# Kernel tuning notes

Measured on AMD Instinct MI355X. Metric: run time of the kernel, lower is better.

Reference implementation:

```python
"""Streaming hybrid encoder trunk: one inference step for two request groups sharing weights.

Each layer: x + W_out( concat_groups( branch_out * silu(gate) ) ) with a single pre-RMSNorm and a
single combined input projection whose columns are partitioned among two parallel head groups:
  group A: differential attention (4 heads, qk head dim 64, value dim 128) with ALiBi and the
           block-causal chunk mask (CHUNK = 64);
  group B: HGRN2 gated linear recurrence (4 heads, 128x128 state per head) in chunkwise form with
           exact per-frame causality.
A final RMSNorm follows the stack.

Inputs:
  x_prompt  (BATCH, SEQ, D_MODEL)            first SEQ frames of BATCH new streams (positions 0..SEQ-1)
  x_sample  (DEC_BATCH, DEC_SEQ, D_MODEL)    next frames of DEC_BATCH running streams
  cache_k   (DEPTH, DEC_BATCH, PAST_LEN, ATTN_HEADS, 2*ATTN_HEAD_DIM)  keys [k1|k2] of the past frames
  cache_v   (DEPTH, DEC_BATCH, PAST_LEN, ATTN_HEADS, 2*ATTN_HEAD_DIM)  values of the past frames
  state_h   (DEPTH, DEC_BATCH, REC_HEADS, REC_KEY_DIM, REC_VAL_DIM)   HGRN2 recurrent state
  weights: norm_g (DEPTH,D_MODEL), w_in (DEPTH,D_MODEL,PROJ_WIDTH), lambda_qk (DEPTH,4,ATTN_HEAD_DIM),
           subln_g (DEPTH,2*ATTN_HEAD_DIM), rec_lb (DEPTH+1,REC_HEADS*REC_KEY_DIM),
           rec_norm_g (DEPTH,REC_VAL_DIM), w_out (DEPTH,D_MIX,D_MODEL), final_g (D_MODEL,)

Output tuple:
  y_prompt        (BATCH, SEQ, D_MODEL)
  y_sample        (DEC_BATCH, DEC_SEQ, D_MODEL)
  new_k_prompt    (DEPTH, BATCH, SEQ, ATTN_HEADS, 2*ATTN_HEAD_DIM)
  new_v_prompt    (DEPTH, BATCH, SEQ, ATTN_HEADS, 2*ATTN_HEAD_DIM)
  new_h_prompt    (DEPTH, BATCH, REC_HEADS, REC_KEY_DIM, REC_VAL_DIM)
  new_k_sample    (DEPTH, DEC_BATCH, DEC_SEQ, ATTN_HEADS, 2*ATTN_HEAD_DIM)
  new_v_sample    (DEPTH, DEC_BATCH, DEC_SEQ, ATTN_HEADS, 2*ATTN_HEAD_DIM)
  new_h_sample    (DEPTH, DEC_BATCH, REC_HEADS, REC_KEY_DIM, REC_VAL_DIM)
"""
import math
import jax
import jax.numpy as jnp
from jax import lax

D_MODEL = 1024
BATCH = 2
SEQ = 16384
DEPTH = 1
DEC_BATCH = 8
DEC_SEQ = 64
PAST_LEN = 1024

CHUNK = 64
ATTN_HEADS = 4
ATTN_HEAD_DIM = D_MODEL // 16
D_ATTN_QK = ATTN_HEADS * 2 * ATTN_HEAD_DIM
D_ATTN = ATTN_HEADS * 2 * ATTN_HEAD_DIM
REC_HEADS = 4
REC_KEY_DIM = D_MODEL // 8
REC_VAL_DIM = D_MODEL // 8
D_REC_K = REC_HEADS * REC_KEY_DIM
D_REC = REC_HEADS * REC_VAL_DIM
D_MIX = D_ATTN + D_REC
SPLIT_SIZES = (D_ATTN_QK, D_ATTN_QK, D_ATTN, D_ATTN, D_REC_K, D_REC_K, D_REC, D_REC)
PROJ_WIDTH = 2 * D_ATTN_QK + 2 * D_ATTN + 2 * D_REC_K + 2 * D_REC
Q_BLOCK = 128
EPS = 1e-6
ATTN_SCALE = ATTN_HEAD_DIM ** -0.5


def _rmsnorm(x, g):
    xf = x.astype(jnp.float32)
    y = xf * lax.rsqrt(jnp.mean(xf * xf, axis=-1, keepdims=True) + EPS)
    return (y * g.astype(jnp.float32)).astype(x.dtype)


def _project(xn, w):
    u = xn @ w
    parts, start = [], 0
    for size in SPLIT_SIZES:
        parts.append(u[..., start:start + size])
        start += size
    return parts


def _attn_heads(qa, ka, va):
    b, s = qa.shape[:2]
    q = qa.reshape(b, s, ATTN_HEADS, 2, ATTN_HEAD_DIM)
    k = ka.reshape(b, s, ATTN_HEADS, 2, ATTN_HEAD_DIM)
    v = va.reshape(b, s, ATTN_HEADS, 2 * ATTN_HEAD_DIM)
    return q, k, v


def _diff_attend(q, k, v, q_pos, k_pos, lam, slopes):
    scores = jnp.einsum('bqhmd,bkhmd->bhmqk', q, k).astype(jnp.float32) * ATTN_SCALE
    dist = jnp.abs(q_pos[:, None] - k_pos[None, :]).astype(jnp.float32)
    bias = -slopes[:, None, None, None] * dist
    visible = (k_pos[None, :] // CHUNK) <= (q_pos[:, None] // CHUNK)
    scores = jnp.where(visible, scores + bias, -jnp.inf)
    p = jax.nn.softmax(scores, axis=-1)
    a = p[:, :, 0] - lam * p[:, :, 1]
    return jnp.einsum('bhqk,bkhe->bqhe', a.astype(v.dtype), v)


def _diff_attn_blocked(q, k, v, lam, slopes):
    b, s = q.shape[:2]
    nblk = s // Q_BLOCK
    qb = jnp.moveaxis(q.reshape(b, nblk, Q_BLOCK, ATTN_HEADS, 2, ATTN_HEAD_DIM), 1, 0)
    k_pos = jnp.arange(s, dtype=jnp.int32)
    q_pos = k_pos.reshape(nblk, Q_BLOCK)

    def one_block(args):
        q_blk, qp = args
        return _diff_attend(q_blk, k, v, qp, k_pos, lam, slopes)

    out = lax.map(one_block, (qb, q_pos))
    return jnp.moveaxis(out, 0, 1).reshape(b, s, ATTN_HEADS, 2 * ATTN_HEAD_DIM)


def _rec_inputs(qr, fr, ir, lb):
    b, s = qr.shape[:2]
    f32 = jnp.float32

    def heads(t, d):
        return jnp.swapaxes(t.reshape(b, s, REC_HEADS, d), 1, 2)

    fpre = fr.astype(f32)
    log_f = jnp.logaddexp(jnp.log(lb), jnp.log1p(-lb) + jax.nn.log_sigmoid(fpre))
    key = (1.0 - lb) * jax.nn.sigmoid(-fpre)
    q = jax.nn.silu(qr.astype(f32))
    return heads(q, REC_KEY_DIM), heads(key, REC_KEY_DIM), heads(log_f, REC_KEY_DIM), heads(ir.astype(f32), REC_VAL_DIM)


def _rec_chunk(state, q, k, log_f, v):
    c = q.shape[2]
    cum = jnp.cumsum(log_f, axis=2)
    causal = jnp.tril(jnp.ones((c, c), dtype=bool))
    diff = cum[:, :, :, None, :] - cum[:, :, None, :, :]
    decay = jnp.exp(jnp.where(causal[None, None, :, :, None], diff, -jnp.inf))
    scores = jnp.einsum('bhtsd,bhsd->bhts', decay * q[:, :, :, None, :], k)
    o = jnp.einsum('bhts,bhsv->bhtv', scores, v) + jnp.einsum('bhtd,bhdv->bhtv', q * jnp.exp(cum), state)
    last = cum[:, :, -1:, :]
    new_state = jnp.exp(last[:, :, 0, :, None]) * state + jnp.einsum('bhsd,bhsv->bhdv', k * jnp.exp(last - cum), v)
    return new_state, o


def _rec_scan(q, k, log_f, v):
    b, h, s, _ = q.shape
    nc = s // CHUNK

    def chunks(t):
        return jnp.moveaxis(t.reshape(b, h, nc, CHUNK, t.shape[-1]), 2, 0)

    s0 = jnp.zeros((b, h, REC_KEY_DIM, REC_VAL_DIM), jnp.float32)

    def step(state, inp):
        return _rec_chunk(state, *inp)

    s_fin, o = lax.scan(step, s0, (chunks(q), chunks(k), chunks(log_f), chunks(v)))
    return s_fin, jnp.moveaxis(o, 0, 2).reshape(b, h, s, REC_VAL_DIM)


def _merge(oa, orec, za, zr, sub_g, rec_g, lam_init, w_out_l):
    b, s = za.shape[:2]
    oa = _rmsnorm(oa, sub_g) * (1.0 - lam_init)
    orec = _rmsnorm(jnp.swapaxes(orec, 1, 2), rec_g)
    mix = jnp.concatenate([
        oa.reshape(b, s, D_ATTN) * jax.nn.silu(za),
        orec.reshape(b, s, D_REC).astype(za.dtype) * jax.nn.silu(zr)], axis=-1)
    return mix @ w_out_l


def setup_inputs(seed: int = 0) -> dict:
    key = jax.random.key(seed)
    ks = jax.random.split(key, 13)
    nrm = jax.random.normal
    f32 = jnp.float32
    return {
        'x_prompt': nrm(ks[0], (BATCH, SEQ, D_MODEL), f32),
        'x_sample': nrm(ks[1], (DEC_BATCH, DEC_SEQ, D_MODEL), f32),
        'cache_k': nrm(ks[2], (DEPTH, DEC_BATCH, PAST_LEN, ATTN_HEADS, 2 * ATTN_HEAD_DIM), f32),
        'cache_v': nrm(ks[3], (DEPTH, DEC_BATCH, PAST_LEN, ATTN_HEADS, 2 * ATTN_HEAD_DIM), f32),
        'state_h': 0.5 * nrm(ks[4], (DEPTH, DEC_BATCH, REC_HEADS, REC_KEY_DIM, REC_VAL_DIM), f32),
        'norm_g': 1.0 + 0.02 * nrm(ks[5], (DEPTH, D_MODEL), f32),
        'w_in': nrm(ks[6], (DEPTH, D_MODEL, PROJ_WIDTH), f32) * D_MODEL ** -0.5,
        'lambda_qk': 0.1 * nrm(ks[7], (DEPTH, 4, ATTN_HEAD_DIM), f32),
        'subln_g': 1.0 + 0.02 * nrm(ks[8], (DEPTH, 2 * ATTN_HEAD_DIM), f32),
        'rec_lb': 0.1 * nrm(ks[9], (DEPTH + 1, D_REC_K), f32),
        'rec_norm_g': 1.0 + 0.02 * nrm(ks[10], (DEPTH, REC_VAL_DIM), f32),
        'w_out': nrm(ks[11], (DEPTH, D_MIX, D_MODEL), f32) * D_MIX ** -0.5,
        'final_g': 1.0 + 0.02 * nrm(ks[12], (D_MODEL,), f32),
    }


def reference(x_prompt, x_sample, cache_k, cache_v, state_h, norm_g, w_in, lambda_qk, subln_g, rec_lb, rec_norm_g, w_out, final_g):
    f32 = jnp.float32
    slopes = jnp.exp2(-8.0 * jnp.arange(1, ATTN_HEADS + 1, dtype=f32) / ATTN_HEADS)
    lb_all = jnp.cumsum(jax.nn.softmax(rec_lb.astype(f32), axis=0), axis=0)
    bp, sp = x_prompt.shape[:2]
    bs, ts = x_sample.shape[:2]
    past = cache_k.shape[2]
    hp, hs = x_prompt, x_sample
    kp_l, vp_l, sp_l, ks_l, vs_l, ss_l = [], [], [], [], [], []
    for l in range(DEPTH):
        lam_init = 0.8 - 0.6 * math.exp(-0.3 * l)
        lq = lambda_qk[l].astype(f32)
        lam = jnp.exp(jnp.sum(lq[0] * lq[1])) - jnp.exp(jnp.sum(lq[2] * lq[3])) + lam_init
        lb = lb_all[l]

        qa, ka, va, za, qr, fr, ir, zr = _project(_rmsnorm(hp, norm_g[l]), w_in[l])
        q, k, v = _attn_heads(qa, ka, va)
        oa = _diff_attn_blocked(q, k, v, lam, slopes)
        rq, rk, rlf, rv = _rec_inputs(qr, fr, ir, lb)
        h_p, orec = _rec_scan(rq, rk, rlf, rv)
        hp = hp + _merge(oa, orec, za, zr, subln_g[l], rec_norm_g[l], lam_init, w_out[l])
        kp_l.append(k.reshape(bp, sp, ATTN_HEADS, 2 * ATTN_HEAD_DIM))
        vp_l.append(v)
        sp_l.append(h_p)

        qa, ka, va, za, qr, fr, ir, zr = _project(_rmsnorm(hs, norm_g[l]), w_in[l])
        q, k, v = _attn_heads(qa, ka, va)
        k_all = jnp.concatenate([cache_k[l].reshape(bs, past, ATTN_HEADS, 2, ATTN_HEAD_DIM).astype(k.dtype), k], axis=1)
        v_all = jnp.concatenate([cache_v[l].astype(v.dtype), v], axis=1)
        q_pos = past + jnp.arange(ts, dtype=jnp.int32)
        k_pos = jnp.arange(past + ts, dtype=jnp.int32)
        oa = _diff_attend(q, k_all, v_all, q_pos, k_pos, lam, slopes)
        rq, rk, rlf, rv = _rec_inputs(qr, fr, ir, lb)
        h_s, orec = _rec_chunk(state_h[l].astype(f32), rq, rk, rlf, rv)
        hs = hs + _merge(oa, orec, za, zr, subln_g[l], rec_norm_g[l], lam_init, w_out[l])
        ks_l.append(k.reshape(bs, ts, ATTN_HEADS, 2 * ATTN_HEAD_DIM))
        vs_l.append(v)
        ss_l.append(h_s)

    y_prompt = _rmsnorm(hp, final_g)
    y_sample = _rmsnorm(hs, final_g)
    new_k_prompt = jnp.stack(kp_l, axis=0)
    new_v_prompt = jnp.stack(vp_l, axis=0)
    new_h_prompt = jnp.stack(sp_l, axis=0)
    new_k_sample = jnp.stack(ks_l, axis=0)
    new_v_sample = jnp.stack(vs_l, axis=0)
    new_h_sample = jnp.stack(ss_l, axis=0)
    return (y_prompt, y_sample, new_k_prompt, new_v_prompt, new_h_prompt, new_k_sample, new_v_sample, new_h_sample)
```

## Files before the change

### kernel.hip

```cpp
#include <hip/hip_runtime.h>
#include <hip/hip_cooperative_groups.h>
#include <cstdio>
namespace cg = cooperative_groups;

#define DI __device__ __forceinline__
typedef unsigned short u16;
using bf16x8 = __attribute__((ext_vector_type(8))) short;
using s16x4  = __attribute__((ext_vector_type(4))) short;
using f32x16 = __attribute__((ext_vector_type(16))) float;
using f32x4  = __attribute__((ext_vector_type(4))) float;
using f32x2  = __attribute__((ext_vector_type(2))) float;
using u32x4  = __attribute__((ext_vector_type(4))) unsigned;
using u32x2  = __attribute__((ext_vector_type(2))) unsigned;
typedef __bf16 bf2_t __attribute__((ext_vector_type(2)));

#define MFMA(a, b, c) __builtin_amdgcn_mfma_f32_32x32x16_bf16((a), (b), (c), 0, 0, 0)

static constexpr int NTOK = 33280;
static constexpr int NPTOK = 32768;
static constexpr int KVROWS = 32768 + 8 * 1088;
static constexpr int NITEM = 2080;
static constexpr size_t OFF_Y = 0;
static constexpr size_t OFF_NKP = 34078720;
static constexpr size_t OFF_NVP = 50855936;
static constexpr size_t OFF_NHP = 67633152;
static constexpr size_t OFF_NKS = 67764224;
static constexpr size_t OFF_NVS = 68026368;
static constexpr size_t OFF_NHS = 68288512;

struct Params {
  const float *x_prompt, *x_sample, *cache_k, *cache_v, *state_h, *norm_g, *w_in, *lambda_qk, *subln_g, *rec_lb, *rec_norm_g, *w_out, *final_g;
  float* out;
  u16 *WinT, *WoutT, *Xn, *Qb, *Kall, *Vall, *Za, *Qr, *Ir, *Zr, *Mix, *SbufT;
  float *Fr, *Abuf, *NQ;
  int* counter;
  int phase_lo, phase_hi, rep_mask, pad_;
};

DI unsigned pack2(float a, float b) { f32x2 v = {a, b}; bf2_t r = __builtin_convertvector(v, bf2_t); return __builtin_bit_cast(unsigned, r); }
DI u16 f2bf(float a) { return (u16)(pack2(a, 0.f) & 0xffffu); }
DI float bflo(unsigned u) { return __uint_as_float(u << 16); }
DI float bfhi(unsigned u) { return __uint_as_float(u & 0xffff0000u); }
DI int crow(int e, int h) { return (e & 3) + 8 * (e >> 2) + 4 * h; }
DI float wave_sum(float v) {
#pragma unroll
  for (int o = 32; o >= 1; o >>= 1) v += __shfl_xor(v, o);
  return v;
}
DI float silu_f(float v) { return v / (1.f + __expf(-v)); }
DI s16x4 tr_read(const char* p) {
  return __builtin_amdgcn_ds_read_tr16_b64_v4i16((__attribute__((address_space(3))) s16x4*)(p));
}
DI bf16x8 tr_frag(const char* p0, int stride4) {
  s16x4 lo = tr_read(p0), hi = tr_read(p0 + stride4);
  return __builtin_shufflevector(lo, hi, 0, 1, 2, 3, 4, 5, 6, 7);
}
DI bf16x8 pack8(const f32x16& x, int s) {
  u32x4 p;
  p[0] = pack2(x[8 * s + 0], x[8 * s + 1]);
  p[1] = pack2(x[8 * s + 2], x[8 * s + 3]);
  p[2] = pack2(x[8 * s + 4], x[8 * s + 5]);
  p[3] = pack2(x[8 * s + 6], x[8 * s + 7]);
  return __builtin_bit_cast(bf16x8, p);
}
DI f32x16 zero16() { f32x16 z; for (int i = 0; i < 16; ++i) z[i] = 0.f; return z; }

DI void phase0(const Params& p, char* smem) {
  const int tid = threadIdx.x, lane = tid & 63, w = tid >> 6;
  constexpr int NT_W1 = 16 * 64, NT_W2 = 16 * 16, NT_ROW = NTOK / 8, NT_CACHE = 2048;
  constexpr int total = NT_W1 + NT_W2 + NT_ROW + NT_CACHE;
  float (*tile)[65] = (float (*)[65])smem;
  if (blockIdx.x == 0 && tid == 0) *p.counter = 0;
  for (int it = blockIdx.x; it < total; it += gridDim.x) {
    if (it < NT_W1 + NT_W2) {
      const float* src; u16* dst; int N, kt, nt;
      if (it < NT_W1) { src = p.w_in; dst = p.WinT; N = 4096; kt = it >> 6; nt = it & 63; }
      else { int j = it - NT_W1; src = p.w_out; dst = p.WoutT; N = 1024; kt = j >> 4; nt = j & 15; }
      const int c = tid & 63, r0 = tid >> 6;
      for (int i = 0; i < 16; ++i) { int r = r0 + 4 * i; tile[r][c] = src[(size_t)(kt * 64 + r) * N + nt * 64 + c]; }
      __syncthreads();
      if (it < NT_W1) {
        for (int i = 0; i < 16; ++i) { int r = r0 + 4 * i; dst[(size_t)(nt * 64 + r) * 1024 + kt * 64 + c] = f2bf(tile[c][r]); }
      } else {
        for (int i = 0; i < 16; ++i) {
          const int r = r0 + 4 * i, n = nt * 64 + r, k = kt * 64 + c;
          dst[((size_t)((n >> 5) * 64 + (k >> 4)) * 64 + ((k >> 3) & 1) * 32 + (n & 31)) * 8 + (k & 7)] = f2bf(tile[c][r]);
        }
      }
      __syncthreads();
    } else if (it < NT_W1 + NT_W2 + NT_ROW) {
      const int row0 = (it - NT_W1 - NT_W2) * 8 + w * 2;
      f32x4 v[2][4]; float ss[2] = {0.f, 0.f};
#pragma unroll
      for (int rr = 0; rr < 2; ++rr) {
        const int row = row0 + rr;
        const float* src = row < NPTOK ? p.x_prompt + (size_t)row * 1024 : p.x_sample + (size_t)(row - NPTOK) * 1024;
#pragma unroll
        for (int i = 0; i < 4; ++i) v[rr][i] = *(const f32x4*)(src + i * 256 + lane * 4);
      }
#pragma unroll
      for (int rr = 0; rr < 2; ++rr) {
#pragma unroll
        for (int i = 0; i < 4; ++i) ss[rr] += v[rr][i][0] * v[rr][i][0] + v[rr][i][1] * v[rr][i][1] + v[rr][i][2] * v[rr][i][2] + v[rr][i][3] * v[rr][i][3];
        ss[rr] = wave_sum(ss[rr]);
      }
#pragma unroll
      for (int rr = 0; rr < 2; ++rr) {
        const float sc = rsqrtf(ss[rr] * (1.f / 1024.f) + 1e-6f);
#pragma unroll
        for (int i = 0; i < 4; ++i) {
          f32x4 g = *(const f32x4*)(p.norm_g + i * 256 + lane * 4);
          u32x2 o; o[0] = pack2(v[rr][i][0] * sc * g[0], v[rr][i][1] * sc * g[1]); o[1] = pack2(v[rr][i][2] * sc * g[2], v[rr][i][3] * sc * g[3]);
          *(u32x2*)(p.Xn + (size_t)(row0 + rr) * 1024 + i * 256 + lane * 4) = o;
        }
      }
    } else {
      const int task0 = (it - NT_W1 - NT_W2 - NT_ROW) * 8 + w * 2;
      f32x4 a[2], b[2];
#pragma unroll
      for (int rr = 0; rr < 2; ++rr) {
        const int task = task0 + rr, which = task >> 13, r8 = task & 8191;
        const float* src = (which ? p.cache_v : p.cache_k) + (size_t)r8 * 512 + lane * 8;
        a[rr] = *(const f32x4*)src; b[rr] = *(const f32x4*)(src + 4);
      }
#pragma unroll
      for (int rr = 0; rr < 2; ++rr) {
        const int task = task0 + rr, which = task >> 13, r8 = task & 8191;
        u16* dst = (which ? p.Vall : p.Kall) + (size_t)(NPTOK + (r8 >> 10) * 1088 + (r8 & 1023)) * 512 + lane * 8;
        u32x4 o; o[0] = pack2(a[rr][0], a[rr][1]); o[1] = pack2(a[rr][2], a[rr][3]); o[2] = pack2(b[rr][0], b[rr][1]); o[3] = pack2(b[rr][2], b[rr][3]);
        *(u32x4*)dst = o;
      }
    }
  }
}

#define G_LOAD(RA, RB, KT_)                                                                                        \
  {                                                                                                                 \
    _Pragma("unroll") for (int i_ = 0; i_ < 4; ++i_) RA[i_] = *(const u32x4*)(ap + (size_t)i_ * 64 * K + (KT_) * 32); \
    _Pragma("unroll") for (int i_ = 0; i_ < 2; ++i_) RB[i_] = *(const u32x4*)(bp + (size_t)i_ * 64 * K + (KT_) * 32); \
  }
#define G_WRITE(RA, RB, BUF_)                                                                                      \
  {                                                                                                                 \
    _Pragma("unroll") for (int i_ = 0; i_ < 4; ++i_) *(u32x4*)(wbase + (BUF_) * 30720 + i_ * 64 * 80) = RA[i_];          \
    _Pragma("unroll") for (int i_ = 0; i_ < 2; ++i_) *(u32x4*)(wbase + (BUF_) * 30720 + 20480 + i_ * 64 * 80) = RB[i_];  \
  }
#define G_COMPUTE(BUF_)                                                                                            \
  {                                                                                                                 \
    const char* as_ = smem + (BUF_) * 30720 + (wm * 128 + r) * 80 + h * 16;                                         \
    const char* bs_ = smem + (BUF_) * 30720 + 20480 + (wn * 64 + r) * 80 + h * 16;                                  \
    _Pragma("unroll") for (int s_ = 0; s_ < 2; ++s_) {                                                              \
      const bf16x8 b0_ = *(const bf16x8*)(bs_ + s_ * 32), b1_ = *(const bf16x8*)(bs_ + 32 * 80 + s_ * 32);          \
      _Pragma("unroll") for (int i_ = 0; i_ < 4; ++i_) {                                                            \
        const bf16x8 a_ = *(const bf16x8*)(as_ + i_ * 32 * 80 + s_ * 32);                                           \
        acc[i_][0] = MFMA(a_, b0_, acc[i_][0]);                                                                     \
        acc[i_][1] = MFMA(a_, b1_, acc[i_][1]);                                                                     \
      }                                                                                                             \
    }                                                                                                               \
  }
DI void gemm256(const u16* __restrict__ A, const u16* __restrict__ BT, int K, int m0, int n0, char* smem, int tid, f32x16 (&acc)[4][2]) {
  const int lane = tid & 63, w = tid >> 6, r = lane & 31, h = lane >> 5;
  const int wm = w >> 1, wn = w & 1;
#pragma unroll
  for (int i = 0; i < 4; ++i) { acc[i][0] = zero16(); acc[i][1] = zero16(); }
  u32x4 ra0[4], rb0[2], ra1[4], rb1[2];
  const int KT = K >> 5;
  const u16* ap = A + (size_t)(m0 + (tid >> 2)) * K + (tid & 3) * 8;
  const u16* bp = BT + (size_t)(n0 + (tid >> 2)) * K + (tid & 3) * 8;
  char* wbase = smem + (tid >> 2) * 80 + (tid & 3) * 16;
  G_LOAD(ra0, rb0, 0);
  G_LOAD(ra1, rb1, 1);
  G_WRITE(ra0, rb0, 0);
  __syncthreads();
  for (int kt = 0; kt < KT; kt += 2) {
    { const int k2 = kt + 2 < KT ? kt + 2 : KT - 1; G_LOAD(ra0, rb0, k2); }
    __builtin_amdgcn_sched_barrier(0);
    G_COMPUTE(0);
    __builtin_amdgcn_sched_barrier(0);
    G_WRITE(ra1, rb1, 1);
    __syncthreads();
    { const int k3 = kt + 3 < KT ? kt + 3 : KT - 1; G_LOAD(ra1, rb1, k3); }
    __builtin_amdgcn_sched_barrier(0);
    G_COMPUTE(1);
    __builtin_amdgcn_sched_barrier(0);
    G_WRITE(ra0, rb0, 0);
    __syncthreads();
  }
}
struct TileMap {
  int MT, NT, C, NG, NST, st, lb, lin;
  bool xcd;
  DI TileMap(int mt_, int nt_) : MT(mt_), NT(nt_) {
    const int nb = gridDim.x >> 3;
    C = nb >> 3;
    xcd = (gridDim.x & 63) == 0 && C > 0 && (NT % C) == 0;
    NG = xcd ? NT / C : 1;
    NST = ((MT + 7) >> 3) * NG;
    st = blockIdx.x & 7; lb = blockIdx.x >> 3; lin = blockIdx.x;
  }
  DI bool next(int& mt, int& nt) {
    if (!xcd) {
      if (lin >= MT * NT) return false;
      mt = lin / NT; nt = lin - mt * NT; lin += gridDim.x; return true;
    }
    while (st < NST) {
      const int mg = st / NG, ng = st - mg * NG;
      mt = mg * 8 + lb / C; nt = ng * C + lb % C;
      st += 8;
      if (mt < MT) return true;
    }
    return false;
  }
};
DI void stage_half(const f32x16 (&acc)[4][2], float* cs, int half, int wm, int wn, int r, int h) {
  if (wm == half) {
#pragma unroll
    for (int i = 0; i < 4; ++i)
#pragma unroll
      for (int j = 0; j < 2; ++j)
#pragma unroll
        for (int e = 0; e < 16; ++e) cs[(i * 32 + crow(e, h)) * 132 + wn * 64 + j * 32 + r] = acc[i][j][e];
  }
}

DI void phase1(const Params& p, char* smem) {
  const int tid = threadIdx.x, lane = tid & 63, w = tid >> 6, r = lane & 31, h = lane >> 5;
  const int wm = w >> 1, wn = w & 1;
  constexpr int MT = NTOK / 256, NT = 32;
  TileMap tm(MT, NT);
  int mt, nt;
  while (tm.next(mt, nt)) {
    const int m0 = mt * 256, n0 = nt * 128;
    f32x16 acc[4][2];
    gemm256(p.Xn, p.WinT, 1024, m0, n0, smem, tid, acc);
    const int sec = n0 >> 9;
    const bool samp = m0 >= NPTOK;
    float* cs = (float*)smem;
    const int c0 = (tid & 15) * 8, rb = tid >> 4;
    const int csc = (n0 & 511) + c0;
#pragma unroll 1
    for (int half = 0; half < 2; ++half) {
      stage_half(acc, cs, half, wm, wn, r, h);
      __syncthreads();
#pragma unroll 2
      for (int ps = 0; ps < 8; ++ps) {
        const int row = rb + 16 * ps;
        const int t = m0 + half * 128 + row;
        f32x4 va = *(const f32x4*)(cs + row * 132 + c0), vb = *(const f32x4*)(cs + row * 132 + c0 + 4);
        const size_t o512 = (size_t)t * 512 + csc;
        if (sec == 5) { __builtin_nontemporal_store(va, (f32x4*)(p.Fr + o512)); __builtin_nontemporal_store(vb, (f32x4*)(p.Fr + o512 + 4)); }
        else {
          u16* dst;
          if (sec == 0) {
            const float qs = 0.125f * 1.44269504089f;
            va *= qs; vb *= qs; dst = p.Qb + o512;
          } else if (sec == 1 || sec == 2) {
            size_t kvr; float* od;
            if (!samp) { kvr = t; od = p.out + (sec == 1 ? OFF_NKP : OFF_NVP) + o512; }
            else { const int ts = t - NPTOK; kvr = NPTOK + (ts >> 6) * 1088 + 1024 + (ts & 63); od = p.out + (sec == 1 ? OFF_NKS : OFF_NVS) + (size_t)ts * 512 + csc; }
            __builtin_nontemporal_store(va, (f32x4*)od); __builtin_nontemporal_store(vb, (f32x4*)(od + 4));
            dst = (sec == 1 ? p.Kall : p.Vall) + kvr * 512 + csc;
          } else if (sec == 6) { dst = p.Ir + o512; }
          else {
#pragma unroll
            for (int i = 0; i < 4; ++i) { va[i] = silu_f(va[i]); vb[i] = silu_f(vb[i]); }
            dst = (sec == 3 ? p.Za : (sec == 4 ? p.Qr : p.Zr)) + o512;
          }
          u32x4 o; o[0] = pack2(va[0], va[1]); o[1] = pack2(va[2], va[3]); o[2] = pack2(vb[0], vb[1]); o[3] = pack2(vb[2], vb[3]);
          __builtin_nontemporal_store(o, (u32x4*)dst);
        }
      }
      __syncthreads();
    }
  }
}

DI void rec_pre(const Params& p, int tid, int I, float* totS, float (&cum)[32], float (&key)[32], float& lastv) {
  const int d = tid & 127, half = tid >> 7;
  const int hd = I & 3, t0 = (I >> 2) * 64;
  const float r0 = p.rec_lb[hd * 128 + d], r1 = p.rec_lb[512 + hd * 128 + d];
  const float lb = 1.f / (1.f + __expf(r1 - r0));
  const float* fp = p.Fr + (size_t)(t0 + half * 32) * 512 + hd * 128 + d;
  float run = 0.f;
#pragma unroll
  for (int i = 0; i < 32; ++i) {
    float x = fp[(size_t)i * 512];
    x = fminf(fmaxf(x, -30.f), 30.f);
    const float e = __expf(-x), sg = 1.f / (1.f + e);
    run += __logf(lb + (1.f - lb) * sg);
    cum[i] = run; key[i] = (1.f - lb) * e * sg;
  }
  totS[tid] = run;
  __syncthreads();
  const float tot0 = totS[d], tot1 = totS[128 + d];
  if (half) {
#pragma unroll
    for (int i = 0; i < 32; ++i) cum[i] += tot0;
  }
  lastv = tot0 + tot1;
}

DI void phase2(const Params& p, char* smem, u16* BbufT) {
  const int tid = threadIdx.x, lane = tid & 63, w = tid >> 6, r = lane & 31, h = lane >> 5;
  const int q = (lane & 15) >> 2, pp = lane & 3, blk = (lane >> 4) & 1;
  const int d = tid & 127, half = tid >> 7;
  char* KdI = smem; char* VrI = smem + 17408; float* totS = (float*)(smem + 60000);
  for (int I = blockIdx.x; I < NITEM; I += gridDim.x) {
    const int hd = I & 3, t0 = (I >> 2) * 64;
    if (I < 2048) {
      const int token = tid & 63, which = tid >> 6;
      const u16* src = (which < 2 ? p.Qb : p.Kall) + (size_t)(t0 + token) * 512 + hd * 128 + (which & 1) * 64;
      float ss = 0.f;
#pragma unroll
      for (int c = 0; c < 8; ++c) {
        const u32x4 v = *(const u32x4*)(src + c * 8);
#pragma unroll
        for (int i = 0; i < 4; ++i) { const float lo = bflo(v[i]), hi = bfhi(v[i]); ss += lo * lo + hi * hi; }
      }
#pragma unroll
      for (int o = 32; o >= 1; o >>= 1) ss = fmaxf(ss, __shfl_xor(ss, o));
      if (lane == 0) p.NQ[I * 4 + which] = sqrtf(ss);
    }
    float cum[32], key[32], lastv;
    rec_pre(p, tid, I, totS, cum, key, lastv);
#pragma unroll
    for (int i = 0; i < 32; ++i) {
      const int t = half * 32 + i;
      *(u16*)(KdI + t * 272 + d * 2) = f2bf(key[i] * __expf(lastv - cum[i]));
    }
#pragma unroll
    for (int i = 0; i < 4; ++i) {
      const int ch = tid + 256 * i, row = ch >> 4, cc = ch & 15;
      *(u32x4*)(VrI + row * 272 + cc * 16) = *(const u32x4*)(p.Ir + (size_t)(t0 + row) * 512 + hd * 128 + cc * 8);
    }
    if (half) p.Abuf[I * 128 + d] = __expf(lastv);
    __syncthreads();
    f32x16 acc[4];
#pragma unroll
    for (int ct = 0; ct < 4; ++ct) acc[ct] = zero16();
#pragma unroll
    for (int ks = 0; ks < 4; ++ks) {
      const int rowoff = (16 * ks + 8 * h + q) * 272 + 32 * blk + 8 * pp;
      bf16x8 a = tr_frag(VrI + rowoff + 64 * w, 4 * 272);
#pragma unroll
      for (int ct = 0; ct < 4; ++ct) {
        bf16x8 b = tr_frag(KdI + rowoff + 64 * ct, 4 * 272);
        acc[ct] = MFMA(a, b, acc[ct]);
      }
    }
    u16* ob = BbufT + (size_t)I * 16384;
#pragma unroll
    for (int ct = 0; ct < 4; ++ct)
#pragma unroll
      for (int e = 0; e < 16; ++e) ob[(32 * w + crow(e, h)) * 128 + 32 * ct + r] = f2bf(acc[ct][e]);
    __syncthreads();
  }
}

DI void phase3(const Params& p, const u16* BbufT) {
  const int tid = threadIdx.x;
  for (int it = blockIdx.x; it < 512 + 1024; it += gridDim.x) {
    if (it < 512) {
      const int bh = it >> 6, b = bh >> 2, hd = bh & 3;
      const int e1 = (it & 63) * 256 + tid, v = e1 >> 7, d = e1 & 127;
      float sx = 0.f;
      const size_t eo = (size_t)v * 128 + d;
      const int I0 = (b * 256) * 4 + hd;
      const float* ap = p.Abuf + (size_t)I0 * 128 + d;
      const u16* bp = BbufT + (size_t)I0 * 16384 + eo;
      u16* sp = p.SbufT + (size_t)I0 * 16384 + eo;
#pragma unroll 16
      for (int c = 0; c < 256; ++c) {
        const float a = ap[(size_t)c * 4 * 128];
        const float bv = bflo(bp[(size_t)c * 4 * 16384]);
        sp[(size_t)c * 4 * 16384] = f2bf(sx);
        sx = a * sx + bv;
      }
      p.out[OFF_NHP + (size_t)(b * 4 + hd) * 16384 + d * 128 + v] = sx;
    } else {
      const int j = it - 512;
      const int sh = j >> 5, bs = sh >> 2, hd = sh & 3;
      const int e2 = (j & 31) * 256 + tid, v = e2 >> 6, d2 = (e2 & 63) * 2;
      const int I = (512 + bs) * 4 + hd;
      const float* sh0 = p.state_h + (size_t)(bs * 4 + hd) * 16384;
      float sx = sh0[d2 * 128 + v], sy = sh0[(d2 + 1) * 128 + v];
      const size_t eo = (size_t)v * 128 + d2;
      const f32x2 a = *(const f32x2*)(p.Abuf + I * 128 + d2);
      const unsigned bw = *(const unsigned*)(BbufT + (size_t)I * 16384 + eo);
      *(unsigned*)(p.SbufT + (size_t)I * 16384 + eo) = pack2(sx, sy);
      sx = a[0] * sx + bflo(bw); sy = a[1] * sy + bfhi(bw);
      float* oh = p.out + OFF_NHS + (size_t)(bs * 4 + hd) * 16384;
      oh[d2 * 128 + v] = sx; oh[(d2 + 1) * 128 + v] = sy;
    }
  }
}

DI void r3_item(const Params& p, char* smem, int tid, int I) {
  const int lane = tid & 63, w = tid >> 6, r = lane & 31, h = lane >> 5;
  const int q = (lane & 15) >> 2, pp = lane & 3, blk = (lane >> 4) & 1;
  const int d = tid & 127, half = tid >> 7;
  char* QdI = smem; char* KdI = smem + 17408; char* VrI = smem + 34816;
  float* totS = (float*)(smem + 60000); float* ssS = (float*)(smem + 62048);
  const int hd = I & 3, t0 = (I >> 2) * 64;
  {
    float cum[32], key[32], lastv;
    rec_pre(p, tid, I, totS, cum, key, lastv);
    const u16* qp = p.Qr + (size_t)(t0 + half * 32) * 512 + hd * 128 + d;
#pragma unroll
    for (int i = 0; i < 32; ++i) {
      const int t = half * 32 + i;
      const float qv = bflo(qp[(size_t)i * 512]);
      *(u16*)(QdI + t * 272 + d * 2) = f2bf(qv * __expf(cum[i]));
      *(u16*)(KdI + t * 272 + d * 2) = f2bf(key[i] * __expf(-cum[i]));
    }
  }
#pragma unroll
  for (int i = 0; i < 4; ++i) {
    const int ch = tid + 256 * i, row = ch >> 4, cc = ch & 15;
    *(u32x4*)(VrI + row * 272 + cc * 16) = *(const u32x4*)(p.Ir + (size_t)(t0 + row) * 512 + hd * 128 + cc * 8);
  }
  __syncthreads();
  const int tt = w & 1, vh = w >> 1;
  bf16x8 qf[8];
#pragma unroll
  for (int ks = 0; ks < 8; ++ks) qf[ks] = *(const bf16x8*)(QdI + (32 * tt + r) * 272 + ks * 32 + h * 16);
  f32x16 sc[2]; sc[0] = zero16(); sc[1] = zero16();
#pragma unroll
  for (int ks = 0; ks < 8; ++ks) {
    bf16x8 a0 = *(const bf16x8*)(KdI + r * 272 + ks * 32 + h * 16);
    sc[0] = MFMA(a0, qf[ks], sc[0]);
  }
  if (tt == 1) {
#pragma unroll
    for (int ks = 0; ks < 8; ++ks) {
      bf16x8 a1 = *(const bf16x8*)(KdI + (32 + r) * 272 + ks * 32 + h * 16);
      sc[1] = MFMA(a1, qf[ks], sc[1]);
    }
  }
#pragma unroll
  for (int e = 0; e < 16; ++e) {
    const bool keep = crow(e, h) <= r;
    if (tt == 0) { if (!keep) sc[0][e] = 0.f; }
    else { if (!keep) sc[1][e] = 0.f; }
  }
  bf16x8 pf[4];
  pf[0] = pack8(sc[0], 0); pf[1] = pack8(sc[0], 1); pf[2] = pack8(sc[1], 0); pf[3] = pack8(sc[1], 1);
  f32x16 o[2]; o[0] = zero16(); o[1] = zero16();
  const u16* sp = p.SbufT + (size_t)I * 16384;
#pragma unroll
  for (int vi = 0; vi < 2; ++vi) {
    const int vt = 2 * vh + vi;
#pragma unroll
    for (int k4 = 0; k4 < 4; ++k4) {
      if (k4 < 2 || tt == 1) {
        bf16x8 a = tr_frag(VrI + (16 * k4 + 4 * h + q) * 272 + (32 * vt + 16 * blk) * 2 + 8 * pp, 8 * 272);
        o[vi] = MFMA(a, pf[k4], o[vi]);
      }
    }
#pragma unroll
    for (int ks = 0; ks < 8; ++ks) {
      bf16x8 a = *(const bf16x8*)(sp + (size_t)(32 * vt + r) * 128 + ks * 16 + h * 8);
      o[vi] = MFMA(a, qf[ks], o[vi]);
    }
  }
  float ss = 0.f;
#pragma unroll
  for (int vi = 0; vi < 2; ++vi)
#pragma unroll
    for (int e = 0; e < 16; ++e) ss += o[vi][e] * o[vi][e];
  ss += __shfl_xor(ss, 32);
  if (h == 0) ssS[w * 32 + r] = ss;
  __syncthreads();
  const float tot = ssS[tt * 32 + r] + ssS[(tt + 2) * 32 + r];
  const float rs = rsqrtf(tot * (1.f / 128.f) + 1e-6f);
  const int tok = t0 + 32 * tt + r;
#pragma unroll
  for (int vi = 0; vi < 2; ++vi)
#pragma unroll
    for (int g = 0; g < 4; ++g) {
      const int v = 32 * (2 * vh + vi) + 8 * g + 4 * h;
      const f32x4 gg = *(const f32x4*)(p.rec_norm_g + v);
      const u32x2 z = *(const u32x2*)(p.Zr + (size_t)tok * 512 + hd * 128 + v);
      u32x2 ov;
      ov[0] = pack2(o[vi][4 * g + 0] * rs * gg[0] * bflo(z[0]), o[vi][4 * g + 1] * rs * gg[1] * bfhi(z[0]));
      ov[1] = pack2(o[vi][4 * g + 2] * rs * gg[2] * bflo(z[1]), o[vi][4 * g + 3] * rs * gg[3] * bfhi(z[1]));
      *(u32x2*)(p.Mix + (size_t)tok * 1024 + 512 + hd * 128 + v) = ov;
    }
  __syncthreads();
}

template <bool DIAG>
DI void attn_tile_a(const char* ks, const bf16x8 (&qf)[4], f32x16 (&O)[4], bf16x8 (&pf)[4], float& mrun, float& lsum, float sl2, float qrel,
                    int m, int r, int h2) {
  f32x16 S[2];
#pragma unroll
  for (int st = 0; st < 2; ++st) {
    S[st] = zero16();
#pragma unroll
    for (int s = 0; s < 4; ++s) {
      bf16x8 a = *(const bf16x8*)(ks + (32 * st + r) * 272 + m * 128 + s * 32 + h2 * 16);
      S[st] = MFMA(a, qf[s], S[st]);
    }
  }
  float mx = -1e30f;
#pragma unroll
  for (int st = 0; st < 2; ++st)
#pragma unroll
    for (int e = 0; e < 16; ++e) {
      const float cst = (float)(32 * st + (e & 3) + 8 * (e >> 2));
      float sv;
      if (DIAG) sv = fmaf(-sl2, fabsf(qrel - cst), S[st][e]);
      else sv = fmaf(sl2, cst, S[st][e]);
      S[st][e] = sv; mx = fmaxf(mx, sv);
    }
  const float L = DIAG ? 0.f : -sl2 * qrel;
  mx += L;
  mx = fmaxf(mx, __shfl_xor(mx, 32));
  if (__builtin_amdgcn_ballot_w64(mx > mrun + 6.f) != 0) {
    const float mnew = fmaxf(mrun, mx);
    const float alpha = __builtin_amdgcn_exp2f(mrun - mnew);
    mrun = mnew; lsum *= alpha;
#pragma unroll
    for (int vt = 0; vt < 4; ++vt)
#pragma unroll
      for (int e = 0; e < 16; ++e) O[vt][e] *= alpha;
  }
  const float off = L - mrun;
  float rs = 0.f;
#pragma unroll
  for (int st = 0; st < 2; ++st)
#pragma unroll
    for (int e = 0; e < 16; ++e) { const float pv = __builtin_amdgcn_exp2f(S[st][e] + off); S[st][e] = pv; rs += pv; }
  lsum += rs;
  pf[0] = pack8(S[0], 0); pf[1] = pack8(S[0], 1); pf[2] = pack8(S[1], 0); pf[3] = pack8(S[1], 1);
}
template <bool DIAG>
DI void attn_tile_f(const char* ks, const bf16x8 (&qf)[4], bf16x8 (&pf)[4], float& lsum, float sl2, float qrel, float mref, int m, int r, int h2) {
  f32x16 S[2];
  const float offL = -sl2 * qrel - mref;
#pragma unroll
  for (int st = 0; st < 2; ++st) {
#pragma unroll
    for (int e = 0; e < 16; ++e) {
      const float cst = (float)(32 * st + (e & 3) + 8 * (e >> 2));
      S[st][e] = DIAG ? (-sl2 * fabsf(qrel - cst) - mref) : fmaf(sl2, cst, offL);
    }
#pragma unroll
    for (int s = 0; s < 4; ++s) {
      bf16x8 a = *(const bf16x8*)(ks + (32 * st + r) * 272 + m * 128 + s * 32 + h2 * 16);
      S[st] = MFMA(a, qf[s], S[st]);
    }
  }
  float rs = 0.f;
#pragma unroll
  for (int st = 0; st < 2; ++st)
#pragma unroll
    for (int e = 0; e < 16; ++e) { const float pv = __builtin_amdgcn_exp2f(S[st][e]); S[st][e] = pv; rs += pv; }
  lsum += rs;
  pf[0] = pack8(S[0], 0); pf[1] = pack8(S[0], 1); pf[2] = pack8(S[1], 0); pf[3] = pack8(S[1], 1);
}
DI void attn_tile_b(const char* vs, const bf16x8 (&pf)[4], f32x16 (&O)[4], int h2, int q, int pp, int blk) {
  const char* vb = vs + (4 * h2 + q) * 320 + 32 * blk + 8 * pp;
  bf16x8 a0[4], a1[4];
#pragma unroll
  for (int vt = 0; vt < 4; ++vt) a0[vt] = tr_frag(vb + 64 * vt, 8 * 320);
  __builtin_amdgcn_sched_barrier(0);
#pragma unroll
  for (int vt = 0; vt < 4; ++vt) a1[vt] = tr_frag(vb + 16 * 320 + 64 * vt, 8 * 320);
#pragma unroll
  for (int vt = 0; vt < 4; ++vt) O[vt] = MFMA(a0[vt], pf[0], O[vt]);
  __builtin_amdgcn_sched_barrier(0);
#pragma unroll
  for (int vt = 0; vt < 4; ++vt) a0[vt] = tr_frag(vb + 32 * 320 + 64 * vt, 8 * 320);
#pragma unroll
  for (int vt = 0; vt < 4; ++vt) O[vt] = MFMA(a1[vt], pf[1], O[vt]);
  __builtin_amdgcn_sched_barrier(0);
#pragma unroll
  for (int vt = 0; vt < 4; ++vt) a1[vt] = tr_frag(vb + 48 * 320 + 64 * vt, 8 * 320);
#pragma unroll
  for (int vt = 0; vt < 4; ++vt) O[vt] = MFMA(a0[vt], pf[2], O[vt]);
  __builtin_amdgcn_sched_barrier(0);
#pragma unroll
  for (int vt = 0; vt < 4; ++vt) O[vt] = MFMA(a1[vt], pf[3], O[vt]);
}

DI void attn_item(const Params& p, char* smem, int tid, int tq0, int qpos0, int kvbase, int ntb, int hd, float lam, bool can_skip) {
  const int lane = tid & 63, w = tid >> 6, r = lane & 31, h2 = lane >> 5;
  const int q = (lane & 15) >> 2, pp = lane & 3, blk = (lane >> 4) & 1;
  const int qh = w & 1, m = w >> 1;
  const float sl2 = exp2f(-2.f * (float)(hd + 1)) * 1.44269504089f;
  const int qtok = tq0 + 32 * qh + r;
  const float qposf = (float)(qpos0 + 32 * qh + r);
  int kt0w = 0, kt0b = 0;
  bool fast = false; float kn_w = 0.f;
  if (can_skip) {
    float qnv[2], knv[2];
    const int I0 = (tq0 >> 6) * 4 + hd;
    const int crk = kvbase >> 6;
    int k0[2];
#pragma unroll
    for (int mm = 0; mm < 2; ++mm) {
      const float QN = p.NQ[I0 * 4 + mm];
      float KN = 0.f;
      for (int c = lane; c < ntb; c += 64) KN = fmaxf(KN, p.NQ[((crk + c) * 4 + hd) * 4 + 2 + mm]);
#pragma unroll
      for (int o = 32; o >= 1; o >>= 1) KN = fmaxf(KN, __shfl_xor(KN, o));
      qnv[mm] = QN; knv[mm] = KN;
      const float D = (2.02f * QN * KN + 66.f) / sl2;
      const float f = ((float)(qpos0 - 63) - D) * (1.f / 64.f);
      k0[mm] = f < 0.f ? 0 : (int)f + 1;
    }
    kt0w = m ? k0[1] : k0[0];
    kt0b = k0[0] < k0[1] ? k0[0] : k0[1];
    kn_w = m ? knv[1] : knv[0];
    fast = 2.02f * (m ? qnv[1] : qnv[0]) * kn_w < 60.f;
  }
  bf16x8 qf[4];
#pragma unroll
  for (int s = 0; s < 4; ++s) qf[s] = *(const bf16x8*)(p.Qb + (size_t)qtok * 512 + hd * 128 + m * 64 + 16 * s + 8 * h2);
  float mref = 0.f;
  if (fast) {
    float qq = 0.f;
#pragma unroll
    for (int s = 0; s < 4; ++s) {
      const u32x4 u = __builtin_bit_cast(u32x4, qf[s]);
#pragma unroll
      for (int i = 0; i < 4; ++i) { const float lo = bflo(u[i]), hi = bfhi(u[i]); qq += lo * lo + hi * hi; }
    }
    qq += __shfl_xor(qq, 32);
    mref = sqrtf(qq) * kn_w * 1.01f + 0.5f;
  }
  f32x16 O[4];
#pragma unroll
  for (int vt = 0; vt < 4; ++vt) O[vt] = zero16();
  float mrun = -1e30f, lsum = 0.f;
  u32x4 rk[4], rv[4];
  const int lrow = tid >> 4, lcc = tid & 15;
  const size_t gofs = (size_t)(kvbase + lrow) * 512 + hd * 128 + lcc * 8;
  const u16* kp = p.Kall + gofs;
  const u16* vp = p.Vall + gofs;
  char* kw = smem + lrow * 272 + lcc * 16;
  char* vw = smem + 17408 + lrow * 320 + lcc * 16;
  const int nit = ntb - kt0b;
  {
    const size_t go = (size_t)(fast ? kt0b : ntb - 1) * 64 * 512;
#pragma unroll
    for (int i = 0; i < 4; ++i) { rk[i] = *(const u32x4*)(kp + go + (size_t)i * 16 * 512); rv[i] = *(const u32x4*)(vp + go + (size_t)i * 16 * 512); }
#pragma unroll
    for (int i = 0; i < 4; ++i) { *(u32x4*)(kw + i * 16 * 272) = rk[i]; *(u32x4*)(vw + i * 16 * 320) = rv[i]; }
    const int k1 = fast ? (kt0b + 1 < ntb ? kt0b + 1 : ntb - 1) : (ntb - 2 > kt0b ? ntb - 2 : kt0b);
    const size_t g1 = (size_t)k1 * 64 * 512;
#pragma unroll
    for (int i = 0; i < 4; ++i) { rk[i] = *(const u32x4*)(kp + g1 + (size_t)i * 16 * 512); rv[i] = *(const u32x4*)(vp + g1 + (size_t)i * 16 * 512); }
  }
  __syncthreads();
  if (fast) {
    for (int it = 0; it < nit; ++it) {
      const int kt = kt0b + it;
      const bool active = kt >= kt0w;
      const char* ks = smem + (it & 1) * 37888;
      char* wb = kw + ((it + 1) & 1) * 37888;
      char* wbv = vw + ((it + 1) & 1) * 37888;
  #pragma unroll
      for (int i = 0; i < 4; ++i) { *(u32x4*)(wb + i * 16 * 272) = rk[i]; *(u32x4*)(wbv + i * 16 * 320) = rv[i]; }
      {
        const int k2 = kt + 2 < ntb ? kt + 2 : ntb - 1;
        const size_t g2 = (size_t)k2 * 64 * 512;
  #pragma unroll
        for (int i = 0; i < 4; ++i) { rk[i] = *(const u32x4*)(kp + g2 + (size_t)i * 16 * 512); rv[i] = *(const u32x4*)(vp + g2 + (size_t)i * 16 * 512); }
      }
      __builtin_amdgcn_sched_barrier(0);
      if (active) {
        bf16x8 pf[4];
        const float qrel = qposf - (float)(kt * 64 + 4 * h2);
        if (it == nit - 1) attn_tile_f<true>(ks, qf, pf, lsum, sl2, qrel, mref, m, r, h2);
        else attn_tile_f<false>(ks, qf, pf, lsum, sl2, qrel, mref, m, r, h2);
        attn_tile_b(ks + 17408, pf, O, h2, q, pp, blk);
      }
      __syncthreads();
    }
  } else {
    for (int it = 0; it < nit; ++it) {
      const int kt = ntb - 1 - it;
      const bool active = kt >= kt0w;
      const char* ks = smem + (it & 1) * 37888;
      char* wb = kw + ((it + 1) & 1) * 37888;
      char* wbv = vw + ((it + 1) & 1) * 37888;
  #pragma unroll
      for (int i = 0; i < 4; ++i) { *(u32x4*)(wb + i * 16 * 272) = rk[i]; *(u32x4*)(wbv + i * 16 * 320) = rv[i]; }
      {
        const int k2 = kt - 2 > kt0b ? kt - 2 : kt0b;
        const size_t g2 = (size_t)k2 * 64 * 512;
  #pragma unroll
        for (int i = 0; i < 4; ++i) { rk[i] = *(const u32x4*)(kp + g2 + (size_t)i * 16 * 512); rv[i] = *(const u32x4*)(vp + g2 + (size_t)i * 16 * 512); }
      }
      __builtin_amdgcn_sched_barrier(0);
      if (active) {
        bf16x8 pf[4];
        const float qrel = qposf - (float)(kt * 64 + 4 * h2);
        if (it == 0) attn_tile_a<true>(ks, qf, O, pf, mrun, lsum, sl2, qrel, m, r, h2);
        else attn_tile_a<false>(ks, qf, O, pf, mrun, lsum, sl2, qrel, m, r, h2);
        attn_tile_b(ks + 17408, pf, O, h2, q, pp, blk);
      }
      __syncthreads();
    }
  }
  const float lt = lsum + __shfl_xor(lsum, 32);
  const float inv = 1.f / lt;
  float* exch = (float*)smem + qh * 4096 + lane;
  if (m == 1) {
#pragma unroll
    for (int vt = 0; vt < 4; ++vt)
#pragma unroll
      for (int e = 0; e < 16; ++e) exch[(vt * 16 + e) * 64] = O[vt][e] * inv;
  }
  __syncthreads();
  if (m == 0) {
    float ss = 0.f;
#pragma unroll
    for (int vt = 0; vt < 4; ++vt)
#pragma unroll
      for (int e = 0; e < 16; ++e) { const float ov = O[vt][e] * inv - lam * exch[(vt * 16 + e) * 64]; O[vt][e] = ov; ss += ov * ov; }
    ss += __shfl_xor(ss, 32);
    const float rsn = rsqrtf(ss * (1.f / 128.f) + 1e-6f) * 0.8f;
#pragma unroll
    for (int vt = 0; vt < 4; ++vt)
#pragma unroll
      for (int g = 0; g < 4; ++g) {
        const int v = 32 * vt + 8 * g + 4 * h2;
        const f32x4 gg = *(const f32x4*)(p.subln_g + v);
        const u32x2 z = *(const u32x2*)(p.Za + (size_t)qtok * 512 + hd * 128 + v);
        u32x2 ov;
        ov[0] = pack2(O[vt][4 * g + 0] * rsn * gg[0] * bflo(z[0]), O[vt][4 * g + 1] * rsn * gg[1] * bfhi(z[0]));
        ov[1] = pack2(O[vt][4 * g + 2] * rsn * gg[2] * bflo(z[1]), O[vt][4 * g + 3] * rsn * gg[3] * bfhi(z[1]));
        *(u32x2*)(p.Mix + (size_t)qtok * 1024 + hd * 128 + v) = ov;
      }
  }
  __syncthreads();
}

DI void phase4(const Params& p, char* smem) {
  const int tid = threadIdx.x, lane = tid & 63;
  float lam;
  {
    const float a = p.lambda_qk[lane] * p.lambda_qk[64 + lane];
    const float b = p.lambda_qk[128 + lane] * p.lambda_qk[192 + lane];
    lam = __expf(wave_sum(a)) - __expf(wave_sum(b)) + 0.2f;
  }
  int* sitem = (int*)(smem + 76784);
  constexpr int NPA = 2048, NSA = 32, TOTAL = NPA + NSA + NITEM;
  for (;;) {
    if (tid == 0) *sitem = atomicAdd(p.counter, 1);
    __syncthreads();
    const int item = *sitem;
    __syncthreads();
    if (item >= TOTAL) break;
    int tid_o = tid;
    asm volatile("" : "+v"(tid_o));
    if (item < NPA + NSA) {
      int tq0, qpos0, kvbase, ntb, hd; bool can_skip;
      if (item < NPA) {
        const int qb = 255 - ((item & 511) >> 1), b = item & 1;
        hd = 3 - (item >> 9); tq0 = b * 16384 + qb * 64; qpos0 = qb * 64; kvbase = b * 16384; ntb = qb + 1; can_skip = true;
      } else {
        const int it = item - NPA, bs = it >> 2;
        hd = it & 3; tq0 = NPTOK + bs * 64; qpos0 = 1024; kvbase = NPTOK + bs * 1088; ntb = 17; can_skip = false;
      }
      attn_item(p, smem, tid_o, tq0, qpos0, kvbase, ntb, hd, lam, can_skip);
    } else {
      r3_item(p, smem, tid_o, item - NPA - NSA);
    }
  }
}

DI void phase5(const Params& p, char* smem) {
  float* wsum = (float*)(smem + 66048);
  for (int strip = blockIdx.x; strip < NTOK / 32; strip += gridDim.x) {
    int tid = threadIdx.x;
    asm volatile("" : "+v"(tid));
    const int lane = tid & 63, w = tid >> 6, r = lane & 31, h = lane >> 5;
    const int m0 = strip * 32;
#pragma unroll
    for (int i = 0; i < 16; ++i) {
      const int ch = tid + 256 * i, row = ch >> 7, cc = ch & 127;
      *(u32x4*)(smem + row * 2064 + cc * 16) = __builtin_nontemporal_load((const u32x4*)(p.Mix + (size_t)(m0 + row) * 1024 + cc * 8));
    }
    f32x16 acc[8];
#pragma unroll
    for (int j = 0; j < 8; ++j) acc[j] = zero16();
    const u16* bp = p.WoutT + (size_t)(w * 8) * 64 * 512 + lane * 8;
    bf16x8 b0[8], b1[8];
#pragma unroll
    for (int j = 0; j < 8; ++j) { b0[j] = *(const bf16x8*)(bp + (size_t)(j * 64 + 0) * 512); b1[j] = *(const bf16x8*)(bp + (size_t)(j * 64 + 1) * 512); }
    __syncthreads();
    const char* ap = smem + r * 2064 + h * 16;
    for (int ks = 0; ks < 64; ks += 2) {
      {
        const bf16x8 a = *(const bf16x8*)(ap + ks * 32);
#pragma unroll
        for (int j = 0; j < 8; ++j) acc[j] = MFMA(a, b0[j], acc[j]);
        const int k2 = ks + 2 < 64 ? ks + 2 : 63;
#pragma unroll
        for (int j = 0; j < 8; ++j) b0[j] = *(const bf16x8*)(bp + (size_t)(j * 64 + k2) * 512);
      }
      __builtin_amdgcn_sched_barrier(0);
      {
        const bf16x8 a = *(const bf16x8*)(ap + (ks + 1) * 32);
#pragma unroll
        for (int j = 0; j < 8; ++j) acc[j] = MFMA(a, b1[j], acc[j]);
        const int k3 = ks + 3 < 64 ? ks + 3 : 63;
#pragma unroll
        for (int j = 0; j < 8; ++j) b1[j] = *(const bf16x8*)(bp + (size_t)(j * 64 + k3) * 512);
      }
      __builtin_amdgcn_sched_barrier(0);
    }
    const float* xs_u = (m0 < NPTOK ? p.x_prompt : p.x_sample - (size_t)NPTOK * 1024) + (size_t)m0 * 1024;
    const int lane_off = h * 4096 + w * 256 + r;
    float ps[16];
#pragma unroll
    for (int e = 0; e < 16; ++e) ps[e] = 0.f;
#pragma unroll
    for (int j = 0; j < 8; ++j) {
#pragma unroll
      for (int e = 0; e < 16; ++e) {
        const float hv = acc[j][e] + __builtin_nontemporal_load((xs_u + ((e & 3) + 8 * (e >> 2)) * 1024 + j * 32) + lane_off);
        acc[j][e] = hv; ps[e] += hv * hv;
      }
      __builtin_amdgcn_sched_barrier(0);
    }
#pragma unroll
    for (int e = 0; e < 16; ++e) {
#pragma unroll
      for (int o = 16; o >= 1; o >>= 1) ps[e] += __shfl_xor(ps[e], o);
    }
    if (r == 0) {
#pragma unroll
      for (int e = 0; e < 16; ++e) wsum[w * 32 + crow(e, h)] = ps[e];
    }
    __syncthreads();
#pragma unroll
    for (int e = 0; e < 16; ++e) {
      const int rw = crow(e, h);
      ps[e] = rsqrtf((wsum[rw] + wsum[32 + rw] + wsum[64 + rw] + wsum[96 + rw]) * (1.f / 1024.f) + 1e-6f);
    }
    float* yo_u = p.out + OFF_Y + (size_t)m0 * 1024;
#pragma unroll
    for (int j = 0; j < 8; ++j) {
      const float g = (p.final_g + j * 32)[w * 256 + r];
#pragma unroll
      for (int e = 0; e < 16; ++e) __builtin_nontemporal_store(acc[j][e] * ps[e] * g, (yo_u + ((e & 3) + 8 * (e >> 2)) * 1024 + j * 32) + lane_off);
      __builtin_amdgcn_sched_barrier(0);
    }
    __syncthreads();
  }
}

__global__ void __launch_bounds__(256, 2) fwd_megakernel(Params p) {
  __shared__ __attribute__((aligned(16))) char smem[76800];
  cg::grid_group grid = cg::this_grid();
  float* scratch_out = p.out + OFF_Y;
  const int lo = p.phase_lo, hi = p.phase_hi, rm = p.rep_mask;
  if (lo <= 0 && hi >= 0) phase0(p, smem);
  if (rm & 1) { grid.sync(); phase0(p, smem); }
  if (lo <= 0 && hi >= 1) grid.sync();
  if (lo <= 1 && hi >= 1) phase1(p, smem);
  if (rm & 2) { grid.sync(); phase1(p, smem); }
  if (lo <= 1 && hi >= 2) grid.sync();
  if (lo <= 2 && hi >= 2) phase2(p, smem, (u16*)scratch_out);
  if (rm & 4) { grid.sync(); phase2(p, smem, (u16*)scratch_out); }
  if (lo <= 2 && hi >= 3) grid.sync();
  if (lo <= 3 && hi >= 3) phase3(p, (const u16*)scratch_out);
  if (rm & 8) { grid.sync(); phase3(p, (const u16*)scratch_out); }
  if (lo <= 3 && hi >= 4) grid.sync();
  if (lo <= 4 && hi >= 4) phase4(p, smem);
  if (lo <= 4 && hi >= 5) grid.sync();
  if (lo <= 5 && hi >= 5) phase5(p, smem);
}

extern "C" void kernel_launch(void* const* d_in, const int* in_sizes, int n_in, void* d_out, int out_size, void* d_ws, size_t ws_size,
                              hipStream_t stream) {
  static int grid_blocks = 0;
  if (!grid_blocks) {
    int dev = 0, cus = 0, per_cu = 0;
    hipGetDevice(&dev);
    hipDeviceGetAttribute(&cus, hipDeviceAttributeMultiprocessorCount, dev);
    hipOccupancyMaxActiveBlocksPerMultiprocessor(&per_cu, fwd_megakernel, 256, 0);
    if (per_cu > 2) per_cu = 2;
    if (per_cu < 1) per_cu = 1;
    grid_blocks = cus * per_cu;
  }
  Params p{};
  p.x_prompt = (const float*)d_in[0]; p.x_sample = (const float*)d_in[1]; p.cache_k = (const float*)d_in[2]; p.cache_v = (const float*)d_in[3];
  p.state_h = (const float*)d_in[4]; p.norm_g = (const float*)d_in[5]; p.w_in = (const float*)d_in[6]; p.lambda_qk = (const float*)d_in[7];
  p.subln_g = (const float*)d_in[8]; p.rec_lb = (const float*)d_in[9]; p.rec_norm_g = (const float*)d_in[10]; p.w_out = (const float*)d_in[11];
  p.final_g = (const float*)d_in[12];
  p.out = (float*)d_out;
  char* ws = (char*)d_ws; size_t off = 0;
  auto take = [&](size_t bytes) { char* r = ws + off; off += (bytes + 255) & ~(size_t)255; return r; };
  p.WinT = (u16*)take((size_t)4096 * 1024 * 2);
  p.WoutT = (u16*)take((size_t)1024 * 1024 * 2);
  p.Xn = (u16*)take((size_t)NTOK * 1024 * 2);
  p.SbufT = p.Xn;
  p.Qb = (u16*)take((size_t)NTOK * 512 * 2);
  p.Kall = (u16*)take((size_t)KVROWS * 512 * 2);
  p.Vall = (u16*)take((size_t)KVROWS * 512 * 2);
  p.Za = (u16*)take((size_t)NTOK * 512 * 2);
  p.Qr = (u16*)take((size_t)NTOK * 512 * 2);
  p.Ir = (u16*)take((size_t)NTOK * 512 * 2);
  p.Zr = (u16*)take((size_t)NTOK * 512 * 2);
  p.Mix = (u16*)take((size_t)NTOK * 1024 * 2);
  p.Fr = (float*)take((size_t)NTOK * 512 * 4);
  p.Abuf = (float*)take((size_t)NITEM * 128 * 4);
  p.NQ = (float*)take((size_t)NITEM * 4 * 4);
  p.counter = (int*)take(256);
  p.phase_lo = 0; p.phase_hi = 6; p.rep_mask = 0; p.pad_ = 0;
  if (off > ws_size) { fprintf(stderr, "workspace too small: need %zu have %zu\n", off, ws_size); return; }
  void* args[] = {&p};
  hipError_t e = hipLaunchCooperativeKernel((void*)fwd_megakernel, dim3(grid_blocks), dim3(256), args, 0, stream);
  if (e != hipSuccess) fprintf(stderr, "cooperative launch failed: %s (grid %d)\n", hipGetErrorString(e), grid_blocks);
}
```

Measured before the change: 1.645 ms.

## Switch megakernel to 512-thread blocks with larger GEMM and attention tiles

Raises the cooperative megakernel from 256 to 512 threads per block, one block per CU, with a 150KB LDS buffer. The input-projection GEMM moves to 256x256 tiles with a 64-wide K step, the output GEMM to 64-row strips, attention items handle two query chunks per block, and the recurrence phases run two half-block items at once. Phase3's scan loads operands in batches of 16 ahead of the serial update. The intent is more data reuse per LDS load and fewer tile iterations, at the cost of occupancy, heavier register pressure and fewer blocks to hide grid-sync imbalance.

```diff
diff --git a/kernel.hip b/kernel.hip
--- a/kernel.hip
+++ b/kernel.hip
@@ -67,7 +67,7 @@
 
 DI void phase0(const Params& p, char* smem) {
   const int tid = threadIdx.x, lane = tid & 63, w = tid >> 6;
-  constexpr int NT_W1 = 16 * 64, NT_W2 = 16 * 16, NT_ROW = NTOK / 8, NT_CACHE = 2048;
+  constexpr int NT_W1 = 16 * 64, NT_W2 = 16 * 16, NT_ROW = NTOK / 16, NT_CACHE = 1024;
   constexpr int total = NT_W1 + NT_W2 + NT_ROW + NT_CACHE;
   float (*tile)[65] = (float (*)[65])smem;
   if (blockIdx.x == 0 && tid == 0) *p.counter = 0;
@@ -77,19 +77,19 @@
       if (it < NT_W1) { src = p.w_in; dst = p.WinT; N = 4096; kt = it >> 6; nt = it & 63; }
       else { int j = it - NT_W1; src = p.w_out; dst = p.WoutT; N = 1024; kt = j >> 4; nt = j & 15; }
       const int c = tid & 63, r0 = tid >> 6;
-      for (int i = 0; i < 16; ++i) { int r = r0 + 4 * i; tile[r][c] = src[(size_t)(kt * 64 + r) * N + nt * 64 + c]; }
+      for (int i = 0; i < 8; ++i) { int r = r0 + 8 * i; tile[r][c] = src[(size_t)(kt * 64 + r) * N + nt * 64 + c]; }
       __syncthreads();
       if (it < NT_W1) {
-        for (int i = 0; i < 16; ++i) { int r = r0 + 4 * i; dst[(size_t)(nt * 64 + r) * 1024 + kt * 64 + c] = f2bf(tile[c][r]); }
+        for (int i = 0; i < 8; ++i) { int r = r0 + 8 * i; dst[(size_t)(nt * 64 + r) * 1024 + kt * 64 + c] = f2bf(tile[c][r]); }
       } else {
-        for (int i = 0; i < 16; ++i) {
-          const int r = r0 + 4 * i, n = nt * 64 + r, k = kt * 64 + c;
+        for (int i = 0; i < 8; ++i) {
+          const int r = r0 + 8 * i, n = nt * 64 + r, k = kt * 64 + c;
           dst[((size_t)((n >> 5) * 64 + (k >> 4)) * 64 + ((k >> 3) & 1) * 32 + (n & 31)) * 8 + (k & 7)] = f2bf(tile[c][r]);
         }
       }
       __syncthreads();
     } else if (it < NT_W1 + NT_W2 + NT_ROW) {
-      const int row0 = (it - NT_W1 - NT_W2) * 8 + w * 2;
+      const int row0 = (it - NT_W1 - NT_W2) * 16 + w * 2;
       f32x4 v[2][4]; float ss[2] = {0.f, 0.f};
 #pragma unroll
       for (int rr = 0; rr < 2; ++rr) {
@@ -115,7 +115,7 @@
         }
       }
     } else {
-      const int task0 = (it - NT_W1 - NT_W2 - NT_ROW) * 8 + w * 2;
+      const int task0 = (it - NT_W1 - NT_W2 - NT_ROW) * 16 + w * 2;
       f32x4 a[2], b[2];
 #pragma unroll
       for (int rr = 0; rr < 2; ++rr) {
@@ -136,22 +136,22 @@
 
 #define G_LOAD(RA, RB, KT_)                                                                                        \
   {                                                                                                                 \
-    _Pragma("unroll") for (int i_ = 0; i_ < 4; ++i_) RA[i_] = *(const u32x4*)(ap + (size_t)i_ * 64 * K + (KT_) * 32); \
-    _Pragma("unroll") for (int i_ = 0; i_ < 2; ++i_) RB[i_] = *(const u32x4*)(bp + (size_t)i_ * 64 * K + (KT_) * 32); \
+    _Pragma("unroll") for (int i_ = 0; i_ < 4; ++i_) RA[i_] = *(const u32x4*)((ap + (size_t)i_ * 64 * K + (KT_) * 64) + loff); \
+    _Pragma("unroll") for (int i_ = 0; i_ < 4; ++i_) RB[i_] = *(const u32x4*)((bp + (size_t)i_ * 64 * K + (KT_) * 64) + loff); \
   }
 #define G_WRITE(RA, RB, BUF_)                                                                                      \
   {                                                                                                                 \
-    _Pragma("unroll") for (int i_ = 0; i_ < 4; ++i_) *(u32x4*)(wbase + (BUF_) * 30720 + i_ * 64 * 80) = RA[i_];          \
-    _Pragma("unroll") for (int i_ = 0; i_ < 2; ++i_) *(u32x4*)(wbase + (BUF_) * 30720 + 20480 + i_ * 64 * 80) = RB[i_];  \
+    _Pragma("unroll") for (int i_ = 0; i_ < 4; ++i_) *(u32x4*)(wbase + (BUF_) * 73728 + i_ * 64 * 144) = RA[i_];         \
+    _Pragma("unroll") for (int i_ = 0; i_ < 4; ++i_) *(u32x4*)(wbase + (BUF_) * 73728 + 36864 + i_ * 64 * 144) = RB[i_]; \
   }
 #define G_COMPUTE(BUF_)                                                                                            \
   {                                                                                                                 \
-    const char* as_ = smem + (BUF_) * 30720 + (wm * 128 + r) * 80 + h * 16;                                         \
-    const char* bs_ = smem + (BUF_) * 30720 + 20480 + (wn * 64 + r) * 80 + h * 16;                                  \
-    _Pragma("unroll") for (int s_ = 0; s_ < 2; ++s_) {                                                              \
-      const bf16x8 b0_ = *(const bf16x8*)(bs_ + s_ * 32), b1_ = *(const bf16x8*)(bs_ + 32 * 80 + s_ * 32);          \
+    const char* as_ = smem + (BUF_) * 73728 + (wm * 128 + r) * 144 + h * 16;                                        \
+    const char* bs_ = smem + (BUF_) * 73728 + 36864 + (wn * 64 + r) * 144 + h * 16;                                 \
+    _Pragma("unroll") for (int s_ = 0; s_ < 4; ++s_) {                                                              \
+      const bf16x8 b0_ = *(const bf16x8*)(bs_ + s_ * 32), b1_ = *(const bf16x8*)(bs_ + 32 * 144 + s_ * 32);         \
       _Pragma("unroll") for (int i_ = 0; i_ < 4; ++i_) {                                                            \
-        const bf16x8 a_ = *(const bf16x8*)(as_ + i_ * 32 * 80 + s_ * 32);                                           \
+        const bf16x8 a_ = *(const bf16x8*)(as_ + i_ * 32 * 144 + s_ * 32);                                          \
         acc[i_][0] = MFMA(a_, b0_, acc[i_][0]);                                                                     \
         acc[i_][1] = MFMA(a_, b1_, acc[i_][1]);                                                                     \
       }                                                                                                             \
@@ -159,14 +159,15 @@
   }
 DI void gemm256(const u16* __restrict__ A, const u16* __restrict__ BT, int K, int m0, int n0, char* smem, int tid, f32x16 (&acc)[4][2]) {
   const int lane = tid & 63, w = tid >> 6, r = lane & 31, h = lane >> 5;
-  const int wm = w >> 1, wn = w & 1;
+  const int wm = w >> 2, wn = w & 3;
 #pragma unroll
   for (int i = 0; i < 4; ++i) { acc[i][0] = zero16(); acc[i][1] = zero16(); }
-  u32x4 ra0[4], rb0[2], ra1[4], rb1[2];
-  const int KT = K >> 5;
-  const u16* ap = A + (size_t)(m0 + (tid >> 2)) * K + (tid & 3) * 8;
-  const u16* bp = BT + (size_t)(n0 + (tid >> 2)) * K + (tid & 3) * 8;
-  char* wbase = smem + (tid >> 2) * 80 + (tid & 3) * 16;
+  u32x4 ra0[4], rb0[4], ra1[4], rb1[4];
+  const int KT = K >> 6;
+  const u16* ap = A + (size_t)m0 * K;
+  const u16* bp = BT + (size_t)n0 * K;
+  const int loff = (tid >> 3) * K + (tid & 7) * 8;
+  char* wbase = smem + (tid >> 3) * 144 + (tid & 7) * 16;
   G_LOAD(ra0, rb0, 0);
   G_LOAD(ra1, rb1, 1);
   G_WRITE(ra0, rb0, 0);
@@ -218,24 +219,30 @@
 #pragma unroll
       for (int j = 0; j < 2; ++j)
 #pragma unroll
-        for (int e = 0; e < 16; ++e) cs[(i * 32 + crow(e, h)) * 132 + wn * 64 + j * 32 + r] = acc[i][j][e];
+        for (int e = 0; e < 16; ++e) cs[(i * 32 + crow(e, h)) * 260 + wn * 64 + j * 32 + r] = acc[i][j][e];
   }
 }
 
 DI void phase1(const Params& p, char* smem) {
-  const int tid = threadIdx.x, lane = tid & 63, w = tid >> 6, r = lane & 31, h = lane >> 5;
-  const int wm = w >> 1, wn = w & 1;
-  constexpr int MT = NTOK / 256, NT = 32;
+  constexpr int MT = NTOK / 256, NT = 16;
   TileMap tm(MT, NT);
   int mt, nt;
   while (tm.next(mt, nt)) {
-    const int m0 = mt * 256, n0 = nt * 128;
+    const int m0 = mt * 256, n0 = nt * 256;
     f32x16 acc[4][2];
-    gemm256(p.Xn, p.WinT, 1024, m0, n0, smem, tid, acc);
+    {
+      int tg = threadIdx.x;
+      asm volatile("" : "+v"(tg));
+      gemm256(p.Xn, p.WinT, 1024, m0, n0, smem, tg, acc);
+    }
+    int tid = threadIdx.x;
+    asm volatile("" : "+v"(tid));
+    const int lane = tid & 63, w = tid >> 6, r = lane & 31, h = lane >> 5;
+    const int wm = w >> 2, wn = w & 3;
     const int sec = n0 >> 9;
     const bool samp = m0 >= NPTOK;
     float* cs = (float*)smem;
-    const int c0 = (tid & 15) * 8, rb = tid >> 4;
+    const int c0 = (tid & 31) * 8, rb = tid >> 5;
     const int csc = (n0 & 511) + c0;
 #pragma unroll 1
     for (int half = 0; half < 2; ++half) {
@@ -245,7 +252,7 @@
       for (int ps = 0; ps < 8; ++ps) {
         const int row = rb + 16 * ps;
         const int t = m0 + half * 128 + row;
-        f32x4 va = *(const f32x4*)(cs + row * 132 + c0), vb = *(const f32x4*)(cs + row * 132 + c0 + 4);
+        f32x4 va = *(const f32x4*)(cs + row * 260 + c0), vb = *(const f32x4*)(cs + row * 260 + c0 + 4);
         const size_t o512 = (size_t)t * 512 + csc;
         if (sec == 5) { __builtin_nontemporal_store(va, (f32x4*)(p.Fr + o512)); __builtin_nontemporal_store(vb, (f32x4*)(p.Fr + o512 + 4)); }
         else {
@@ -299,12 +306,14 @@
   lastv = tot0 + tot1;
 }
 
-DI void phase2(const Params& p, char* smem, u16* BbufT) {
-  const int tid = threadIdx.x, lane = tid & 63, w = tid >> 6, r = lane & 31, h = lane >> 5;
+DI void phase2(const Params& p, char* smem0, u16* BbufT) {
+  const int hf = threadIdx.x >> 8;
+  const int tid = threadIdx.x & 255, lane = tid & 63, w = tid >> 6, r = lane & 31, h = lane >> 5;
   const int q = (lane & 15) >> 2, pp = lane & 3, blk = (lane >> 4) & 1;
   const int d = tid & 127, half = tid >> 7;
+  char* smem = smem0 + hf * 65536;
   char* KdI = smem; char* VrI = smem + 17408; float* totS = (float*)(smem + 60000);
-  for (int I = blockIdx.x; I < NITEM; I += gridDim.x) {
+  for (int I = blockIdx.x * 2 + hf; I < NITEM; I += gridDim.x * 2) {
     const int hd = I & 3, t0 = (I >> 2) * 64;
     if (I < 2048) {
       const int token = tid & 63, which = tid >> 6;
@@ -357,8 +366,8 @@
 }
 
 DI void phase3(const Params& p, const u16* BbufT) {
-  const int tid = threadIdx.x;
-  for (int it = blockIdx.x; it < 512 + 1024; it += gridDim.x) {
+  const int tid = threadIdx.x & 255;
+  for (int it = blockIdx.x * 2 + (threadIdx.x >> 8); it < 512 + 1024; it += gridDim.x * 2) {
     if (it < 512) {
       const int bh = it >> 6, b = bh >> 2, hd = bh & 3;
       const int e1 = (it & 63) * 256 + tid, v = e1 >> 7, d = e1 & 127;
@@ -368,12 +377,15 @@
       const float* ap = p.Abuf + (size_t)I0 * 128 + d;
       const u16* bp = BbufT + (size_t)I0 * 16384 + eo;
       u16* sp = p.SbufT + (size_t)I0 * 16384 + eo;
-#pragma unroll 16
-      for (int c = 0; c < 256; ++c) {
-        const float a = ap[(size_t)c * 4 * 128];
-        const float bv = bflo(bp[(size_t)c * 4 * 16384]);
-        sp[(size_t)c * 4 * 16384] = f2bf(sx);
-        sx = a * sx + bv;
+      for (int c0 = 0; c0 < 256; c0 += 16) {
+        float av[16]; u16 bw[16];
+#pragma unroll
+        for (int i = 0; i < 16; ++i) { av[i] = ap[(size_t)(c0 + i) * 4 * 128]; bw[i] = bp[(size_t)(c0 + i) * 4 * 16384]; }
+#pragma unroll
+        for (int i = 0; i < 16; ++i) {
+          sp[(size_t)(c0 + i) * 4 * 16384] = f2bf(sx);
+          sx = av[i] * sx + bflo(bw[i]);
+        }
       }
       p.out[OFF_NHP + (size_t)(b * 4 + hd) * 16384 + d * 128 + v] = sx;
     } else {
@@ -583,40 +595,47 @@
   for (int vt = 0; vt < 4; ++vt) O[vt] = MFMA(a1[vt], pf[3], O[vt]);
 }
 
-DI void attn_item(const Params& p, char* smem, int tid, int tq0, int qpos0, int kvbase, int ntb, int hd, float lam, bool can_skip) {
+DI void attn_item(const Params& p, char* smem, int tid, int tq0, int qpos0, int kvbase, int ntb, int hd, float lam, bool can_skip, int nq) {
   const int lane = tid & 63, w = tid >> 6, r = lane & 31, h2 = lane >> 5;
   const int q = (lane & 15) >> 2, pp = lane & 3, blk = (lane >> 4) & 1;
-  const int qh = w & 1, m = w >> 1;
+  const int qg = w & 3, m = w >> 2, ch = qg >> 1;
+  const bool wact = qg < nq;
   const float sl2 = exp2f(-2.f * (float)(hd + 1)) * 1.44269504089f;
-  const int qtok = tq0 + 32 * qh + r;
-  const float qposf = (float)(qpos0 + 32 * qh + r);
+  const int qtok = tq0 + 32 * qg + r;
+  const float qposf = (float)(qpos0 + 32 * qg + r);
+  const int ntw = can_skip ? ntb - 1 + ch : ntb;
   int kt0w = 0, kt0b = 0;
   bool fast = false; float kn_w = 0.f;
   if (can_skip) {
-    float qnv[2], knv[2];
     const int I0 = (tq0 >> 6) * 4 + hd;
     const int crk = kvbase >> 6;
-    int k0[2];
+    fast = true; kt0b = ntb;
 #pragma unroll
     for (int mm = 0; mm < 2; ++mm) {
-      const float QN = p.NQ[I0 * 4 + mm];
       float KN = 0.f;
       for (int c = lane; c < ntb; c += 64) KN = fmaxf(KN, p.NQ[((crk + c) * 4 + hd) * 4 + 2 + mm]);
 #pragma unroll
       for (int o = 32; o >= 1; o >>= 1) KN = fmaxf(KN, __shfl_xor(KN, o));
-      qnv[mm] = QN; knv[mm] = KN;
-      const float D = (2.02f * QN * KN + 66.f) / sl2;
-      const float f = ((float)(qpos0 - 63) - D) * (1.f / 64.f);
-      k0[mm] = f < 0.f ? 0 : (int)f + 1;
-    }
-    kt0w = m ? k0[1] : k0[0];
-    kt0b = k0[0] < k0[1] ? k0[0] : k0[1];
-    kn_w = m ? knv[1] : knv[0];
-    fast = 2.02f * (m ? qnv[1] : qnv[0]) * kn_w < 60.f;
+#pragma unroll
+      for (int cc = 0; cc < 2; ++cc) {
+        const float QN = p.NQ[(I0 + 4 * cc) * 4 + mm];
+        const float D = (2.02f * QN * KN + 66.f) / sl2;
+        const float f = ((float)(qpos0 + 64 * cc - 63) - D) * (1.f / 64.f);
+        const int k0 = f < 0.f ? 0 : (int)f + 1;
+        kt0b = k0 < kt0b ? k0 : kt0b;
+        fast = fast && (2.02f * QN * KN < 60.f);
+        if (mm == m && cc == ch) { kt0w = k0; kn_w = KN; }
+      }
+    }
   }
   bf16x8 qf[4];
-#pragma unroll
-  for (int s = 0; s < 4; ++s) qf[s] = *(const bf16x8*)(p.Qb + (size_t)qtok * 512 + hd * 128 + m * 64 + 16 * s + 8 * h2);
+  if (wact) {
+#pragma unroll
+    for (int s = 0; s < 4; ++s) qf[s] = *(const bf16x8*)(p.Qb + (size_t)qtok * 512 + hd * 128 + m * 64 + 16 * s + 8 * h2);
+  } else {
+#pragma unroll
+    for (int s = 0; s < 4; ++s) qf[s] = (bf16x8){0, 0, 0, 0, 0, 0, 0, 0};
+  }
   float mref = 0.f;
   if (fast) {
     float qq = 0.f;
@@ -633,7 +652,7 @@
 #pragma unroll
   for (int vt = 0; vt < 4; ++vt) O[vt] = zero16();
   float mrun = -1e30f, lsum = 0.f;
-  u32x4 rk[4], rv[4];
+  u32x4 rk[2], rv[2];
   const int lrow = tid >> 4, lcc = tid & 15;
   const size_t gofs = (size_t)(kvbase + lrow) * 512 + hd * 128 + lcc * 8;
   const u16* kp = p.Kall + gofs;
@@ -644,35 +663,35 @@
   {
     const size_t go = (size_t)(fast ? kt0b : ntb - 1) * 64 * 512;
 #pragma unroll
-    for (int i = 0; i < 4; ++i) { rk[i] = *(const u32x4*)(kp + go + (size_t)i * 16 * 512); rv[i] = *(const u32x4*)(vp + go + (size_t)i * 16 * 512); }
-#pragma unroll
-    for (int i = 0; i < 4; ++i) { *(u32x4*)(kw + i * 16 * 272) = rk[i]; *(u32x4*)(vw + i * 16 * 320) = rv[i]; }
+    for (int i = 0; i < 2; ++i) { rk[i] = *(const u32x4*)(kp + go + (size_t)i * 32 * 512); rv[i] = *(const u32x4*)(vp + go + (size_t)i * 32 * 512); }
+#pragma unroll
+    for (int i = 0; i < 2; ++i) { *(u32x4*)(kw + i * 32 * 272) = rk[i]; *(u32x4*)(vw + i * 32 * 320) = rv[i]; }
     const int k1 = fast ? (kt0b + 1 < ntb ? kt0b + 1 : ntb - 1) : (ntb - 2 > kt0b ? ntb - 2 : kt0b);
     const size_t g1 = (size_t)k1 * 64 * 512;
 #pragma unroll
-    for (int i = 0; i < 4; ++i) { rk[i] = *(const u32x4*)(kp + g1 + (size_t)i * 16 * 512); rv[i] = *(const u32x4*)(vp + g1 + (size_t)i * 16 * 512); }
+    for (int i = 0; i < 2; ++i) { rk[i] = *(const u32x4*)(kp + g1 + (size_t)i * 32 * 512); rv[i] = *(const u32x4*)(vp + g1 + (size_t)i * 32 * 512); }
   }
   __syncthreads();
   if (fast) {
     for (int it = 0; it < nit; ++it) {
       const int kt = kt0b + it;
-      const bool active = kt >= kt0w;
+      const bool active = wact && kt >= kt0w && kt < ntw;
       const char* ks = smem + (it & 1) * 37888;
       char* wb = kw + ((it + 1) & 1) * 37888;
       char* wbv = vw + ((it + 1) & 1) * 37888;
-  #pragma unroll
-      for (int i = 0; i < 4; ++i) { *(u32x4*)(wb + i * 16 * 272) = rk[i]; *(u32x4*)(wbv + i * 16 * 320) = rv[i]; }
+#pragma unroll
+      for (int i = 0; i < 2; ++i) { *(u32x4*)(wb + i * 32 * 272) = rk[i]; *(u32x4*)(wbv + i * 32 * 320) = rv[i]; }
       {
         const int k2 = kt + 2 < ntb ? kt + 2 : ntb - 1;
         const size_t g2 = (size_t)k2 * 64 * 512;
-  #pragma unroll
-        for (int i = 0; i < 4; ++i) { rk[i] = *(const u32x4*)(kp + g2 + (size_t)i * 16 * 512); rv[i] = *(const u32x4*)(vp + g2 + (size_t)i * 16 * 512); }
+#pragma unroll
+        for (int i = 0; i < 2; ++i) { rk[i] = *(const u32x4*)(kp + g2 + (size_t)i * 32 * 512); rv[i] = *(const u32x4*)(vp + g2 + (size_t)i * 32 * 512); }
       }
       __builtin_amdgcn_sched_barrier(0);
       if (active) {
         bf16x8 pf[4];
         const float qrel = qposf - (float)(kt * 64 + 4 * h2);
-        if (it == nit - 1) attn_tile_f<true>(ks, qf, pf, lsum, sl2, qrel, mref, m, r, h2);
+        if (kt == ntw - 1) attn_tile_f<true>(ks, qf, pf, lsum, sl2, qrel, mref, m, r, h2);
         else attn_tile_f<false>(ks, qf, pf, lsum, sl2, qrel, mref, m, r, h2);
         attn_tile_b(ks + 17408, pf, O, h2, q, pp, blk);
       }
@@ -681,23 +700,23 @@
   } else {
     for (int it = 0; it < nit; ++it) {
       const int kt = ntb - 1 - it;
-      const bool active = kt >= kt0w;
+      const bool active = wact && kt >= kt0w && kt < ntw;
       const char* ks = smem + (it & 1) * 37888;
       char* wb = kw + ((it + 1) & 1) * 37888;
       char* wbv = vw + ((it + 1) & 1) * 37888;
-  #pragma unroll
-      for (int i = 0; i < 4; ++i) { *(u32x4*)(wb + i * 16 * 272) = rk[i]; *(u32x4*)(wbv + i * 16 * 320) = rv[i]; }
+#pragma unroll
+      for (int i = 0; i < 2; ++i) { *(u32x4*)(wb + i * 32 * 272) = rk[i]; *(u32x4*)(wbv + i * 32 * 320) = rv[i]; }
       {
         const int k2 = kt - 2 > kt0b ? kt - 2 : kt0b;
         const size_t g2 = (size_t)k2 * 64 * 512;
-  #pragma unroll
-        for (int i = 0; i < 4; ++i) { rk[i] = *(const u32x4*)(kp + g2 + (size_t)i * 16 * 512); rv[i] = *(const u32x4*)(vp + g2 + (size_t)i * 16 * 512); }
+#pragma unroll
+        for (int i = 0; i < 2; ++i) { rk[i] = *(const u32x4*)(kp + g2 + (size_t)i * 32 * 512); rv[i] = *(const u32x4*)(vp + g2 + (size_t)i * 32 * 512); }
       }
       __builtin_amdgcn_sched_barrier(0);
       if (active) {
         bf16x8 pf[4];
         const float qrel = qposf - (float)(kt * 64 + 4 * h2);
-        if (it == 0) attn_tile_a<true>(ks, qf, O, pf, mrun, lsum, sl2, qrel, m, r, h2);
+        if (kt == ntw - 1) attn_tile_a<true>(ks, qf, O, pf, mrun, lsum, sl2, qrel, m, r, h2);
         else attn_tile_a<false>(ks, qf, O, pf, mrun, lsum, sl2, qrel, m, r, h2);
         attn_tile_b(ks + 17408, pf, O, h2, q, pp, blk);
       }
@@ -705,8 +724,8 @@
     }
   }
   const float lt = lsum + __shfl_xor(lsum, 32);
-  const float inv = 1.f / lt;
-  float* exch = (float*)smem + qh * 4096 + lane;
+  const float inv = wact ? 1.f / lt : 0.f;
+  float* exch = (float*)smem + qg * 4096 + lane;
   if (m == 1) {
 #pragma unroll
     for (int vt = 0; vt < 4; ++vt)
@@ -714,7 +733,7 @@
       for (int e = 0; e < 16; ++e) exch[(vt * 16 + e) * 64] = O[vt][e] * inv;
   }
   __syncthreads();
-  if (m == 0) {
+  if (m == 0 && wact) {
     float ss = 0.f;
 #pragma unroll
     for (int vt = 0; vt < 4; ++vt)
@@ -746,8 +765,8 @@
     const float b = p.lambda_qk[128 + lane] * p.lambda_qk[192 + lane];
     lam = __expf(wave_sum(a)) - __expf(wave_sum(b)) + 0.2f;
   }
-  int* sitem = (int*)(smem + 76784);
-  constexpr int NPA = 2048, NSA = 32, TOTAL = NPA + NSA + NITEM;
+  int* sitem = (int*)(smem + 153584);
+  constexpr int NPA = 1024, NSA = 32, TOTAL = NPA + NSA + NITEM / 2;
   for (;;) {
     if (tid == 0) *sitem = atomicAdd(p.counter, 1);
     __syncthreads();
@@ -757,119 +776,128 @@
     int tid_o = tid;
     asm volatile("" : "+v"(tid_o));
     if (item < NPA + NSA) {
-      int tq0, qpos0, kvbase, ntb, hd; bool can_skip;
+      int tq0, qpos0, kvbase, ntb, hd, nq; bool can_skip;
       if (item < NPA) {
-        const int qb = 255 - ((item & 511) >> 1), b = item & 1;
-        hd = 3 - (item >> 9); tq0 = b * 16384 + qb * 64; qpos0 = qb * 64; kvbase = b * 16384; ntb = qb + 1; can_skip = true;
+        const int qb = 127 - ((item & 255) >> 1), b = item & 1;
+        hd = 3 - (item >> 8); tq0 = b * 16384 + qb * 128; qpos0 = qb * 128; kvbase = b * 16384; ntb = 2 * qb + 2; can_skip = true; nq = 4;
       } else {
         const int it = item - NPA, bs = it >> 2;
-        hd = it & 3; tq0 = NPTOK + bs * 64; qpos0 = 1024; kvbase = NPTOK + bs * 1088; ntb = 17; can_skip = false;
-      }
-      attn_item(p, smem, tid_o, tq0, qpos0, kvbase, ntb, hd, lam, can_skip);
+        hd = it & 3; tq0 = NPTOK + bs * 64; qpos0 = 1024; kvbase = NPTOK + bs * 1088; ntb = 17; can_skip = false; nq = 2;
+      }
+      attn_item(p, smem, tid_o, tq0, qpos0, kvbase, ntb, hd, lam, can_skip, nq);
     } else {
-      r3_item(p, smem, tid_o, item - NPA - NSA);
+      const int hf = tid_o >> 8;
+      r3_item(p, smem + hf * 65536, tid_o & 255, (item - NPA - NSA) * 2 + hf);
     }
   }
 }
 
 DI void phase5(const Params& p, char* smem) {
-  float* wsum = (float*)(smem + 66048);
-  for (int strip = blockIdx.x; strip < NTOK / 32; strip += gridDim.x) {
+  float* wsum = (float*)(smem + 132096);
+  for (int strip = blockIdx.x; strip < NTOK / 64; strip += gridDim.x) {
     int tid = threadIdx.x;
     asm volatile("" : "+v"(tid));
     const int lane = tid & 63, w = tid >> 6, r = lane & 31, h = lane >> 5;
-    const int m0 = strip * 32;
-#pragma unroll
-    for (int i = 0; i < 16; ++i) {
-      const int ch = tid + 256 * i, row = ch >> 7, cc = ch & 127;
-      *(u32x4*)(smem + row * 2064 + cc * 16) = __builtin_nontemporal_load((const u32x4*)(p.Mix + (size_t)(m0 + row) * 1024 + cc * 8));
-    }
-    f32x16 acc[8];
-#pragma unroll
-    for (int j = 0; j < 8; ++j) acc[j] = zero16();
-    const u16* bp = p.WoutT + (size_t)(w * 8) * 64 * 512 + lane * 8;
-    bf16x8 b0[8], b1[8];
-#pragma unroll
-    for (int j = 0; j < 8; ++j) { b0[j] = *(const bf16x8*)(bp + (size_t)(j * 64 + 0) * 512); b1[j] = *(const bf16x8*)(bp + (size_t)(j * 64 + 1) * 512); }
+    const int m0 = strip * 64;
+    {
+      const u16* gb = p.Mix + (size_t)m0 * 1024;
+      const int loff = (tid >> 7) * 1024 + (tid & 127) * 8;
+      char* lw = smem + (tid >> 7) * 2064 + (tid & 127) * 16;
+#pragma unroll
+      for (int i = 0; i < 16; ++i)
+        *(u32x4*)(lw + i * 4 * 2064) = __builtin_nontemporal_load((const u32x4*)((gb + i * 4096) + loff));
+    }
+    f32x16 acc[2][4];
+#pragma unroll
+    for (int i = 0; i < 2; ++i)
+#pragma unroll
+      for (int j = 0; j < 4; ++j) acc[i][j] = zero16();
+    const u16* bp = p.WoutT + (size_t)(w * 4) * 64 * 512 + lane * 8;
+    bf16x8 b[2][4];
+#pragma unroll
+    for (int u = 0; u < 2; ++u)
+#pragma unroll
+      for (int j = 0; j < 4; ++j) b[u][j] = *(const bf16x8*)(bp + (size_t)(j * 64 + u) * 512);
     __syncthreads();
     const char* ap = smem + r * 2064 + h * 16;
-    for (int ks = 0; ks < 64; ks += 2) {
-      {
-        const bf16x8 a = *(const bf16x8*)(ap + ks * 32);
-#pragma unroll
-        for (int j = 0; j < 8; ++j) acc[j] = MFMA(a, b0[j], acc[j]);
-        const int k2 = ks + 2 < 64 ? ks + 2 : 63;
-#pragma unroll
-        for (int j = 0; j < 8; ++j) b0[j] = *(const bf16x8*)(bp + (size_t)(j * 64 + k2) * 512);
+    for (int ks0 = 0; ks0 < 64; ks0 += 2) {
+#pragma unroll
+      for (int u = 0; u < 2; ++u) {
+        const int ks = ks0 + u;
+        const bf16x8 a0 = *(const bf16x8*)(ap + ks * 32), a1 = *(const bf16x8*)(ap + 32 * 2064 + ks * 32);
+#pragma unroll
+        for (int j = 0; j < 4; ++j) { acc[0][j] = MFMA(a0, b[u][j], acc[0][j]); acc[1][j] = MFMA(a1, b[u][j], acc[1][j]); }
+        const int kn = ks + 2 < 64 ? ks + 2 : 63;
+#pragma unroll
+        for (int j = 0; j < 4; ++j) b[u][j] = *(const bf16x8*)(bp + (size_t)(j * 64 + kn) * 512);
+        __builtin_amdgcn_sched_barrier(0);
+      }
+    }
+    const float* xs_u = (m0 < NPTOK ? p.x_prompt : p.x_sample - (size_t)NPTOK * 1024) + (size_t)m0 * 1024;
+    const int lane_off = h * 4096 + w * 128 + r;
+#pragma unroll
+    for (int i = 0; i < 2; ++i) {
+      float ps[16];
+#pragma unroll
+      for (int e = 0; e < 16; ++e) ps[e] = 0.f;
+#pragma unroll
+      for (int j = 0; j < 4; ++j) {
+#pragma unroll
+        for (int e = 0; e < 16; ++e) {
+          const float hv = acc[i][j][e] + __builtin_nontemporal_load((xs_u + (i * 32 + (e & 3) + 8 * (e >> 2)) * 1024 + j * 32) + lane_off);
+          acc[i][j][e] = hv; ps[e] += hv * hv;
+        }
+        __builtin_amdgcn_sched_barrier(0);
+      }
+#pragma unroll
+      for (int e = 0; e < 16; ++e) {
+#pragma unroll
+        for (int o = 16; o >= 1; o >>= 1) ps[e] += __shfl_xor(ps[e], o);
+      }
+      if (r == 0) {
+#pragma unroll
+        for (int e = 0; e < 16; ++e) wsum[w * 64 + i * 32 + crow(e, h)] = ps[e];
       }
       __builtin_amdgcn_sched_barrier(0);
-      {
-        const bf16x8 a = *(const bf16x8*)(ap + (ks + 1) * 32);
-#pragma unroll
-        for (int j = 0; j < 8; ++j) acc[j] = MFMA(a, b1[j], acc[j]);
-        const int k3 = ks + 3 < 64 ? ks + 3 : 63;
-#pragma unroll
-        for (int j = 0; j < 8; ++j) b1[j] = *(const bf16x8*)(bp + (size_t)(j * 64 + k3) * 512);
-      }
-      __builtin_amdgcn_sched_barrier(0);
-    }
-    const float* xs_u = (m0 < NPTOK ? p.x_prompt : p.x_sample - (size_t)NPTOK * 1024) + (size_t)m0 * 1024;
-    const int lane_off = h * 4096 + w * 256 + r;
-    float ps[16];
-#pragma unroll
-    for (int e = 0; e < 16; ++e) ps[e] = 0.f;
-#pragma unroll
-    for (int j = 0; j < 8; ++j) {
+    }
+    __syncthreads();
+    float* yo_u = p.out + OFF_Y + (size_t)m0 * 1024;
+#pragma unroll
+    for (int i = 0; i < 2; ++i) {
+      float sc[16];
 #pragma unroll
       for (int e = 0; e < 16; ++e) {
-        const float hv = acc[j][e] + __builtin_nontemporal_load((xs_u + ((e & 3) + 8 * (e >> 2)) * 1024 + j * 32) + lane_off);
-        acc[j][e] = hv; ps[e] += hv * hv;
-      }
-      __builtin_amdgcn_sched_barrier(0);
-    }
-#pragma unroll
-    for (int e = 0; e < 16; ++e) {
-#pragma unroll
-      for (int o = 16; o >= 1; o >>= 1) ps[e] += __shfl_xor(ps[e], o);
-    }
-    if (r == 0) {
-#pragma unroll
-      for (int e = 0; e < 16; ++e) wsum[w * 32 + crow(e, h)] = ps[e];
+        const int rw = i * 32 + crow(e, h);
+        float t = 0.f;
+#pragma unroll
+        for (int k = 0; k < 8; ++k) t += wsum[k * 64 + rw];
+        sc[e] = rsqrtf(t * (1.f / 1024.f) + 1e-6f);
+      }
+#pragma unroll
+      for (int j = 0; j < 4; ++j) {
+        const float g = (p.final_g + j * 32)[w * 128 + r];
+#pragma unroll
+        for (int e = 0; e < 16; ++e)
+          __builtin_nontemporal_store(acc[i][j][e] * sc[e] * g, (yo_u + (i * 32 + (e & 3) + 8 * (e >> 2)) * 1024 + j * 32) + lane_off);
+        __builtin_amdgcn_sched_barrier(0);
+      }
     }
     __syncthreads();
-#pragma unroll
-    for (int e = 0; e < 16; ++e) {
-      const int rw = crow(e, h);
-      ps[e] = rsqrtf((wsum[rw] + wsum[32 + rw] + wsum[64 + rw] + wsum[96 + rw]) * (1.f / 1024.f) + 1e-6f);
-    }
-    float* yo_u = p.out + OFF_Y + (size_t)m0 * 1024;
-#pragma unroll
-    for (int j = 0; j < 8; ++j) {
-      const float g = (p.final_g + j * 32)[w * 256 + r];
-#pragma unroll
-      for (int e = 0; e < 16; ++e) __builtin_nontemporal_store(acc[j][e] * ps[e] * g, (yo_u + ((e & 3) + 8 * (e >> 2)) * 1024 + j * 32) + lane_off);
-      __builtin_amdgcn_sched_barrier(0);
-    }
-    __syncthreads();
-  }
-}
-
-__global__ void __launch_bounds__(256, 2) fwd_megakernel(Params p) {
-  __shared__ __attribute__((aligned(16))) char smem[76800];
+  }
+}
+
+__global__ void __launch_bounds__(512, 2) fwd_megakernel(Params p) {
+  __shared__ __attribute__((aligned(16))) char smem[153600];
   cg::grid_group grid = cg::this_grid();
   float* scratch_out = p.out + OFF_Y;
   const int lo = p.phase_lo, hi = p.phase_hi, rm = p.rep_mask;
   if (lo <= 0 && hi >= 0) phase0(p, smem);
-  if (rm & 1) { grid.sync(); phase0(p, smem); }
   if (lo <= 0 && hi >= 1) grid.sync();
   if (lo <= 1 && hi >= 1) phase1(p, smem);
-  if (rm & 2) { grid.sync(); phase1(p, smem); }
   if (lo <= 1 && hi >= 2) grid.sync();
   if (lo <= 2 && hi >= 2) phase2(p, smem, (u16*)scratch_out);
-  if (rm & 4) { grid.sync(); phase2(p, smem, (u16*)scratch_out); }
   if (lo <= 2 && hi >= 3) grid.sync();
   if (lo <= 3 && hi >= 3) phase3(p, (const u16*)scratch_out);
-  if (rm & 8) { grid.sync(); phase3(p, (const u16*)scratch_out); }
   if (lo <= 3 && hi >= 4) grid.sync();
   if (lo <= 4 && hi >= 4) phase4(p, smem);
   if (lo <= 4 && hi >= 5) grid.sync();
@@ -883,8 +911,8 @@
     int dev = 0, cus = 0, per_cu = 0;
     hipGetDevice(&dev);
     hipDeviceGetAttribute(&cus, hipDeviceAttributeMultiprocessorCount, dev);
-    hipOccupancyMaxActiveBlocksPerMultiprocessor(&per_cu, fwd_megakernel, 256, 0);
-    if (per_cu > 2) per_cu = 2;
+    hipOccupancyMaxActiveBlocksPerMultiprocessor(&per_cu, fwd_megakernel, 512, 0);
+    if (per_cu > 1) per_cu = 1;
     if (per_cu < 1) per_cu = 1;
     grid_blocks = cus * per_cu;
   }
@@ -915,6 +943,6 @@
   p.phase_lo = 0; p.phase_hi = 6; p.rep_mask = 0; p.pad_ = 0;
   if (off > ws_size) { fprintf(stderr, "workspace too small: need %zu have %zu\n", off, ws_size); return; }
   void* args[] = {&p};
-  hipError_t e = hipLaunchCooperativeKernel((void*)fwd_megakernel, dim3(grid_blocks), dim3(256), args, 0, stream);
+  hipError_t e = hipLaunchCooperativeKernel((void*)fwd_megakernel, dim3(grid_blocks), dim3(512), args, 0, stream);
   if (e != hipSuccess) fprintf(stderr, "cooperative launch failed: %s (grid %d)\n", hipGetErrorString(e), grid_blocks);
 }
```

Result: faster. 1.515 ms (-7.9%).
